# Optimization experiments

Measured on AMD Instinct MI355X. Metric: run time of the kernel, lower is better.

The kernel has to match this reference:

```python
"""Two-layer hybrid bidirectional encoder trunk with parallel head groups.

Each layer applies one combined input projection to the residual stream x (B, L, D_MODEL).
Its column blocks feed four token mixers that run side by side on the same input:
  A) GQA softmax attention with per-head RMS-normed q/k and 2-D axial rotary positions,
     swept in 128-query blocks;
  B) HGRN2 gated linear recurrence with state expansion and a per-layer forget lower bound
     (forward and backward scans, summed);
  C) Mamba-2 SSD with grouped B/C heads and a centred depthwise conv (forward and backward, summed);
  D) GLA linear attention with a low-rank data-dependent gate (forward and backward, summed).
Each branch output is multiplied by a SiLU gate path of its own width. The four branch outputs
are concatenated (D_INNER = 2 * D_MODEL) and sent through one output projection. Each layer ends
with DeepNorm post-LayerNorm: x <- LN(alpha * x + out).
Input x: (BATCH, SEQ, D_MODEL) float32.  Output: (BATCH, SEQ, D_MODEL).
"""
import math
import jax, jax.numpy as jnp
from jax import lax

D_MODEL = 1024
BATCH = 4
SEQ = 4096
DEPTH = 2

D_INNER = 2 * D_MODEL
GROUP_WIDTH = D_INNER // 4
GRID_W = 64

ATTN_HEADS = 8
ATTN_KV_HEADS = 2
ATTN_HEAD_DIM = GROUP_WIDTH // ATTN_HEADS
Q_BLOCK = 128
ROPE_THETA = 10000.0

HGRN_HEADS = 4
HGRN_WIDTH = GROUP_WIDTH
HGRN_HEAD_V = HGRN_WIDTH // HGRN_HEADS
HGRN_EXPAND = 128
HGRN_KEY_WIDTH = HGRN_HEADS * HGRN_EXPAND

SSD_HEADS = 8
SSD_HEAD_DIM = GROUP_WIDTH // SSD_HEADS
SSD_WIDTH = SSD_HEADS * SSD_HEAD_DIM
SSD_GROUPS = 2
SSD_STATE = 128
SSD_CONV_WIDTH = 5
SSD_CONV_CH = SSD_WIDTH + 2 * SSD_GROUPS * SSD_STATE
SSD_CHUNK = 128

GLA_HEADS = 4
GLA_WIDTH = GROUP_WIDTH
GLA_KEY_WIDTH = GLA_WIDTH // 2
GLA_HEAD_K = GLA_KEY_WIDTH // GLA_HEADS
GLA_HEAD_V = GLA_WIDTH // GLA_HEADS
GLA_GATE_RANK = 16
GLA_GATE_NORMALIZER = 16.0

LIN_CHUNK = 64

DEEPNORM_ALPHA = (2 * DEPTH) ** 0.25
DEEPNORM_BETA = (8 * DEPTH) ** -0.25

IN_SPLITS = (
    ATTN_HEADS * ATTN_HEAD_DIM, ATTN_KV_HEADS * ATTN_HEAD_DIM, ATTN_KV_HEADS * ATTN_HEAD_DIM, GROUP_WIDTH,
    HGRN_KEY_WIDTH, HGRN_KEY_WIDTH, HGRN_KEY_WIDTH, HGRN_WIDTH, HGRN_WIDTH,
    SSD_CONV_CH, SSD_HEADS, SSD_HEADS, SSD_WIDTH,
    GLA_KEY_WIDTH, GLA_KEY_WIDTH, GLA_WIDTH, GLA_GATE_RANK, GLA_GATE_RANK, GLA_WIDTH,
)
N_IN = sum(IN_SPLITS)


def rms_norm(x, gain, eps=1e-6):
    xf = x.astype(jnp.float32)
    y = xf * lax.rsqrt(jnp.mean(xf * xf, axis=-1, keepdims=True) + eps)
    return (y * gain.astype(jnp.float32)).astype(x.dtype)


def layer_norm(x, gain, bias, eps=1e-5):
    xf = x.astype(jnp.float32)
    mu = jnp.mean(xf, axis=-1, keepdims=True)
    xc = xf - mu
    var = jnp.mean(xc * xc, axis=-1, keepdims=True)
    return (xc * lax.rsqrt(var + eps) * gain.astype(jnp.float32) + bias.astype(jnp.float32)).astype(x.dtype)


def split_columns(h, sizes):
    cuts = []
    acc = 0
    for w in sizes[:-1]:
        acc += w
        cuts.append(acc)
    return jnp.split(h, cuts, axis=-1)


def flip_seq(t):
    return jnp.flip(t, axis=1)


def axial_rope_tables(n_tokens):
    rows = n_tokens // GRID_W
    row_pos = jnp.repeat(jnp.arange(rows, dtype=jnp.float32), GRID_W)
    col_pos = jnp.tile(jnp.arange(GRID_W, dtype=jnp.float32), rows)
    axis_dim = ATTN_HEAD_DIM // 2
    inv_freq = jnp.power(ROPE_THETA, -jnp.arange(0, axis_dim, 2, dtype=jnp.float32) / axis_dim)
    ang_r = row_pos[:, None] * inv_freq
    ang_c = col_pos[:, None] * inv_freq
    return (jnp.cos(ang_r), jnp.sin(ang_r), jnp.cos(ang_c), jnp.sin(ang_c))


def _rotate(x, cos, sin):
    x1, x2 = jnp.split(x, 2, axis=-1)
    cos = cos[None, :, None, :].astype(x.dtype)
    sin = sin[None, :, None, :].astype(x.dtype)
    return jnp.concatenate([x1 * cos - x2 * sin, x2 * cos + x1 * sin], axis=-1)


def apply_axial_rope(x, rope):
    cos_r, sin_r, cos_c, sin_c = rope
    x_row, x_col = jnp.split(x, 2, axis=-1)
    return jnp.concatenate([_rotate(x_row, cos_r, sin_r), _rotate(x_col, cos_c, sin_c)], axis=-1)


def attention_branch(q_raw, k_raw, v_raw, z, q_gain, k_gain, rope):
    Bsz, L, _ = q_raw.shape
    group = ATTN_HEADS // ATTN_KV_HEADS
    q = rms_norm(q_raw.reshape(Bsz, L, ATTN_HEADS, ATTN_HEAD_DIM), q_gain)
    k = rms_norm(k_raw.reshape(Bsz, L, ATTN_KV_HEADS, ATTN_HEAD_DIM), k_gain)
    v = v_raw.reshape(Bsz, L, ATTN_KV_HEADS, ATTN_HEAD_DIM)
    q = apply_axial_rope(q, rope)
    k = apply_axial_rope(k, rope)
    q = q.reshape(Bsz, L // Q_BLOCK, Q_BLOCK, ATTN_KV_HEADS, group, ATTN_HEAD_DIM).transpose(1, 0, 2, 3, 4, 5)
    scale = ATTN_HEAD_DIM ** -0.5

    def attend(q_blk):
        s = jnp.einsum('bqkgd,bskd->bkgqs', q_blk, k).astype(jnp.float32) * scale
        p = jax.nn.softmax(s, axis=-1).astype(v.dtype)
        return jnp.einsum('bkgqs,bskd->bqkgd', p, v)

    o = lax.map(attend, q)
    o = o.transpose(1, 0, 2, 3, 4, 5).reshape(Bsz, L, ATTN_HEADS * ATTN_HEAD_DIM)
    return o * jax.nn.silu(z)


def chunked_gated_scan(q, k, v, log_g):
    '''S_t = diag(exp(log_g_t)) S_{t-1} + k_t v_t^T ;  o_t = S_t^T q_t.
    q, k, log_g: (B, L, H, K); v: (B, L, H, V) -> o: (B, L, H, V).'''
    Bsz, L, H, K = q.shape
    V = v.shape[-1]
    n_chunks = L // LIN_CHUNK
    f32 = jnp.float32

    def to_chunks(t):
        return t.astype(f32).reshape(Bsz, n_chunks, LIN_CHUNK, H, t.shape[-1]).transpose(1, 0, 3, 2, 4)

    qc, kc, vc, gc = to_chunks(q), to_chunks(k), to_chunks(v), to_chunks(log_g)
    lower = jnp.tril(jnp.ones((LIN_CHUNK, LIN_CHUNK), bool))[:, :, None]

    def step(state, blk):
        qi, ki, vi, gi = blk
        b = jnp.cumsum(gi, axis=2)
        rel = jnp.where(lower, b[:, :, :, None, :] - b[:, :, None, :, :], -jnp.inf)
        scores = jnp.einsum('bhtk,bhsk,bhtsk->bhts', qi, ki, jnp.exp(rel))
        out = (jnp.einsum('bhts,bhsv->bhtv', scores, vi)
               + jnp.einsum('bhtk,bhkv->bhtv', qi * jnp.exp(b), state))
        b_end = b[:, :, -1:, :]
        state = (jnp.exp(b_end[:, :, 0, :])[..., None] * state
                 + jnp.einsum('bhsk,bhsv->bhkv', ki * jnp.exp(b_end - b), vi))
        return state, out

    state0 = jnp.zeros((Bsz, H, K, V), f32)
    _, out = lax.scan(step, state0, (qc, kc, vc, gc))
    return out.transpose(1, 0, 3, 2, 4).reshape(Bsz, L, H, V).astype(v.dtype)


def bidirectional_gated_scan(q, k_fwd, log_g_fwd, k_bwd, log_g_bwd, v):
    o_f = chunked_gated_scan(q, k_fwd, v, log_g_fwd)
    o_b = flip_seq(chunked_gated_scan(flip_seq(q), flip_seq(k_bwd), flip_seq(v), flip_seq(log_g_bwd)))
    return o_f + o_b


def hgrn2_branch(q_raw, f_fwd_raw, f_bwd_raw, i_raw, z, lower_bound, norm_gain):
    Bsz, L, _ = q_raw.shape
    key_shape = (Bsz, L, HGRN_HEADS, HGRN_EXPAND)
    q = jax.nn.silu(q_raw).reshape(key_shape) * (HGRN_EXPAND ** -0.5)
    v = i_raw.reshape(Bsz, L, HGRN_HEADS, HGRN_HEAD_V)
    lb = jnp.maximum(lower_bound.astype(jnp.float32), 0.0).reshape(HGRN_HEADS, HGRN_EXPAND)
    log_lb = jnp.log(lb)
    log_1m_lb = jnp.log1p(-lb)

    def forget(f_raw):
        f = f_raw.astype(jnp.float32).reshape(key_shape)
        log_f = jnp.logaddexp(log_lb, log_1m_lb + jax.nn.log_sigmoid(f))
        one_minus_f = jnp.exp(log_1m_lb + jax.nn.log_sigmoid(-f))
        return one_minus_f, log_f

    k_f, g_f = forget(f_fwd_raw)
    k_b, g_b = forget(f_bwd_raw)
    o = bidirectional_gated_scan(q, k_f, g_f, k_b, g_b, v).reshape(Bsz, L, HGRN_WIDTH)
    return rms_norm(o, norm_gain) * jax.nn.silu(z)


def segsum(a):
    T = a.shape[-1]
    ae = jnp.broadcast_to(a[..., None], a.shape + (T,))
    cs = jnp.cumsum(jnp.where(jnp.tril(jnp.ones((T, T), bool), -1), ae, 0.0), axis=-2)
    return jnp.where(jnp.tril(jnp.ones((T, T), bool)), cs, -jnp.inf)


def ssd_scan(x, dt, a_coef, b_in, c_in):
    '''h_t = exp(dt_t A) h_{t-1} + dt_t B_t x_t^T ; y_t = h_t^T C_t  (chunked SSD form).
    x: (B,L,H,P), dt: (B,L,H) f32, a_coef: (H,) negative, b_in/c_in: (B,L,G,N) -> (B,L,H,P) f32.'''
    Bsz, L, H, P = x.shape
    G, N = b_in.shape[-2], b_in.shape[-1]
    R = H // G
    C = SSD_CHUNK
    nc = L // C
    f32 = jnp.float32
    xdt = (x.astype(f32) * dt[..., None]).reshape(Bsz, nc, C, G, R, P)
    a = (dt * a_coef).reshape(Bsz, nc, C, H).transpose(0, 1, 3, 2)
    a_cs = jnp.cumsum(a, axis=-1)
    bc = b_in.astype(f32).reshape(Bsz, nc, C, G, N)
    cc = c_in.astype(f32).reshape(Bsz, nc, C, G, N)
    decay_in = jnp.exp(segsum(a)).reshape(Bsz, nc, G, R, C, C)
    cb = jnp.einsum('bclgn,bcsgn->bcgls', cc, bc)
    y_diag = jnp.einsum('bcgls,bcgrls,bcsgrp->bclgrp', cb, decay_in, xdt)
    decay_to_end = jnp.exp(a_cs[..., -1:] - a_cs).reshape(Bsz, nc, G, R, C)
    states = jnp.einsum('bclgn,bcgrl,bclgrp->bcgrpn', bc, decay_to_end, xdt)
    states = jnp.concatenate([jnp.zeros_like(states[:, :1]), states], axis=1)
    chunk_a = jnp.pad(a_cs[..., -1].transpose(0, 2, 1), ((0, 0), (0, 0), (1, 0)))
    decay_chunk = jnp.exp(segsum(chunk_a)).reshape(Bsz, G, R, nc + 1, nc + 1)
    states = jnp.einsum('bgrzc,bcgrpn->bzgrpn', decay_chunk, states)[:, :-1]
    y_off = jnp.einsum('bclgn,bcgrpn,bcgrl->bclgrp', cc, states, jnp.exp(a_cs).reshape(Bsz, nc, G, R, C))
    return (y_diag + y_off).reshape(Bsz, L, H, P)


def centred_depthwise_conv(u, w, b):
    width, ch = w.shape
    y = lax.conv_general_dilated(u, w[:, None, :].astype(u.dtype), window_strides=(1,),
                                 padding=[((width - 1) // 2, width // 2)],
                                 dimension_numbers=('NWC', 'WIO', 'NWC'),
                                 feature_group_count=ch)
    return y + b.astype(u.dtype)


def ssd_branch(xbc, dt_fwd_raw, dt_bwd_raw, z, conv_w, conv_b, dt_bias, a_log, d_skip, norm_gain):
    Bsz, L, _ = xbc.shape
    f32 = jnp.float32
    u = jax.nn.silu(centred_depthwise_conv(xbc, conv_w, conv_b))
    xs, b_in, c_in = jnp.split(u, [SSD_WIDTH, SSD_WIDTH + SSD_GROUPS * SSD_STATE], axis=-1)
    xs = xs.reshape(Bsz, L, SSD_HEADS, SSD_HEAD_DIM)
    b_in = b_in.reshape(Bsz, L, SSD_GROUPS, SSD_STATE)
    c_in = c_in.reshape(Bsz, L, SSD_GROUPS, SSD_STATE)
    dt_f = jax.nn.softplus(dt_fwd_raw.astype(f32) + dt_bias[0].astype(f32))
    dt_b = jax.nn.softplus(dt_bwd_raw.astype(f32) + dt_bias[1].astype(f32))
    a_f = -jnp.exp(a_log[0].astype(f32))
    a_b = -jnp.exp(a_log[1].astype(f32))
    y_f = ssd_scan(xs, dt_f, a_f, b_in, c_in)
    y_b = flip_seq(ssd_scan(flip_seq(xs), flip_seq(dt_b), a_b, flip_seq(b_in), flip_seq(c_in)))
    y = y_f + y_b + d_skip.astype(f32)[:, None] * xs.astype(f32)
    y = y.reshape(Bsz, L, SSD_WIDTH).astype(z.dtype)
    return rms_norm(y * jax.nn.silu(z), norm_gain)


def gla_branch(q_raw, k_raw, v_raw, gk_fwd_low, gk_bwd_low, z, gk_w2, gk_b, norm_gain):
    Bsz, L, _ = q_raw.shape
    key_shape = (Bsz, L, GLA_HEADS, GLA_HEAD_K)
    q = q_raw.reshape(key_shape) * (GLA_HEAD_K ** -0.5)
    k = k_raw.reshape(key_shape)
    v = v_raw.reshape(Bsz, L, GLA_HEADS, GLA_HEAD_V)

    def log_gate(low, w2, b2):
        gk = jnp.einsum('bsr,rk->bsk', low, w2) + b2
        return (jax.nn.log_sigmoid(gk.astype(jnp.float32)) / GLA_GATE_NORMALIZER).reshape(key_shape)

    g_f = log_gate(gk_fwd_low, gk_w2[0], gk_b[0])
    g_b = log_gate(gk_bwd_low, gk_w2[1], gk_b[1])
    o = bidirectional_gated_scan(q, k, g_f, k, g_b, v)
    o = rms_norm(o, norm_gain).reshape(Bsz, L, GLA_WIDTH)
    return o * jax.nn.silu(z)


def setup_inputs(seed: int = 0) -> dict:
    key = jax.random.key(seed)
    ks = jax.random.split(key, 20)
    f32 = jnp.float32

    def nrm(k, shape, scale):
        return jax.random.normal(k, shape, f32) * scale

    x = nrm(ks[0], (BATCH, SEQ, D_MODEL), 1.0)
    w_in = nrm(ks[1], (DEPTH, D_MODEL, N_IN), D_MODEL ** -0.5)
    attn_q_norm = 1.0 + nrm(ks[2], (DEPTH, ATTN_HEAD_DIM), 0.02)
    attn_k_norm = 1.0 + nrm(ks[3], (DEPTH, ATTN_HEAD_DIM), 0.02)
    hgrn_lb_logits = nrm(ks[4], (DEPTH, HGRN_KEY_WIDTH), 0.1)
    hgrn_norm = 1.0 + nrm(ks[5], (DEPTH, HGRN_WIDTH), 0.02)
    ssd_conv_w = nrm(ks[6], (DEPTH, SSD_CONV_WIDTH, SSD_CONV_CH), SSD_CONV_WIDTH ** -0.5)
    ssd_conv_b = nrm(ks[7], (DEPTH, SSD_CONV_CH), 0.02)
    dt0 = jnp.exp(jax.random.uniform(ks[8], (DEPTH, 2, SSD_HEADS), f32,
                                     minval=math.log(1e-3), maxval=math.log(1e-1)))
    ssd_dt_bias = dt0 + jnp.log(-jnp.expm1(-dt0))
    ssd_a_log = jnp.log(jax.random.uniform(ks[9], (DEPTH, 2, SSD_HEADS), f32, minval=1.0, maxval=16.0))
    ssd_d = 1.0 + nrm(ks[10], (DEPTH, SSD_HEADS), 0.02)
    ssd_norm = 1.0 + nrm(ks[11], (DEPTH, SSD_WIDTH), 0.02)
    gla_gk_w2 = nrm(ks[12], (DEPTH, 2, GLA_GATE_RANK, GLA_KEY_WIDTH), GLA_GATE_RANK ** -0.5)
    gla_gk_b = nrm(ks[13], (DEPTH, 2, GLA_KEY_WIDTH), 0.02)
    gla_norm = 1.0 + nrm(ks[14], (DEPTH, GLA_HEAD_V), 0.02)
    w_out = nrm(ks[15], (DEPTH, D_INNER, D_MODEL), (D_INNER ** -0.5) * DEEPNORM_BETA)
    ln_g = 1.0 + nrm(ks[16], (DEPTH, D_MODEL), 0.02)
    ln_b = nrm(ks[17], (DEPTH, D_MODEL), 0.02)
    return {'x': x, 'w_in': w_in, 'attn_q_norm': attn_q_norm, 'attn_k_norm': attn_k_norm,
            'hgrn_lb_logits': hgrn_lb_logits, 'hgrn_norm': hgrn_norm,
            'ssd_conv_w': ssd_conv_w, 'ssd_conv_b': ssd_conv_b, 'ssd_dt_bias': ssd_dt_bias,
            'ssd_a_log': ssd_a_log, 'ssd_d': ssd_d, 'ssd_norm': ssd_norm,
            'gla_gk_w2': gla_gk_w2, 'gla_gk_b': gla_gk_b, 'gla_norm': gla_norm,
            'w_out': w_out, 'ln_g': ln_g, 'ln_b': ln_b}


def reference(x, w_in, attn_q_norm, attn_k_norm, hgrn_lb_logits, hgrn_norm,
              ssd_conv_w, ssd_conv_b, ssd_dt_bias, ssd_a_log, ssd_d, ssd_norm,
              gla_gk_w2, gla_gk_b, gla_norm, w_out, ln_g, ln_b):
    L = x.shape[1]
    rope = axial_rope_tables(L)
    lower_bounds = jnp.cumsum(jax.nn.softmax(hgrn_lb_logits.astype(jnp.float32), axis=0), axis=0)
    lower_bounds = lower_bounds - lower_bounds[0]
    for i in range(DEPTH):
        h = jnp.einsum('bsd,dn->bsn', x, w_in[i])
        (a_q, a_k, a_v, a_z,
         h_q, h_ff, h_fb, h_i, h_z,
         s_xbc, s_dtf, s_dtb, s_z,
         g_q, g_k, g_v, g_lf, g_lb, g_z) = split_columns(h, IN_SPLITS)
        y_a = attention_branch(a_q, a_k, a_v, a_z, attn_q_norm[i], attn_k_norm[i], rope)
        y_h = hgrn2_branch(h_q, h_ff, h_fb, h_i, h_z, lower_bounds[i], hgrn_norm[i])
        y_s = ssd_branch(s_xbc, s_dtf, s_dtb, s_z, ssd_conv_w[i], ssd_conv_b[i],
                         ssd_dt_bias[i], ssd_a_log[i], ssd_d[i], ssd_norm[i])
        y_g = gla_branch(g_q, g_k, g_v, g_lf, g_lb, g_z, gla_gk_w2[i], gla_gk_b[i], gla_norm[i])
        mixed = jnp.concatenate([y_a.astype(x.dtype), y_h.astype(x.dtype),
                                 y_s.astype(x.dtype), y_g.astype(x.dtype)], axis=-1)
        out = jnp.einsum('bsn,nd->bsd', mixed, w_out[i])
        x = layer_norm(DEEPNORM_ALPHA * x + out, ln_g[i], ln_b[i])
    return x
```

## Files before the change

kernel.hip:

```cpp
#include <hip/hip_runtime.h>
#include <hip/hip_cooperative_groups.h>
#include <stdint.h>
#include <stdio.h>
namespace cg = cooperative_groups;

#ifndef ONE_LAUNCH
#define ONE_LAUNCH 1
#endif

#ifndef PH_MASK
#define PH_MASK 0xFFF
#endif
#ifndef PROBE_ST
#define PROBE_ST -1
#endif
#ifndef PROBE_REP
#define PROBE_REP 0
#endif
#ifndef PROBE_PHMAX
#define PROBE_PHMAX 0
#endif
#ifndef PROBE_PHMIN
#define PROBE_PHMIN 0
#endif
#ifndef PROBE_TYPE
#define PROBE_TYPE -1
#endif
#ifndef PROBE_LO
#define PROBE_LO 0
#endif
#ifndef PROBE_HI
#define PROBE_HI 100000
#endif
#define DEV __device__ __forceinline__
typedef unsigned short bf16_t;
typedef short bf16x8 __attribute__((ext_vector_type(8)));
typedef float f32x16 __attribute__((ext_vector_type(16)));
typedef unsigned u32x4 __attribute__((ext_vector_type(4)));
typedef float f32x4 __attribute__((ext_vector_type(4)));

constexpr int NT = 512;
constexpr int T_ALL = 16384, TH = 8192, SEQ = 4096, DM = 1024, NPAD = 7168, DI = 2048, NIN = 6960;
constexpr int A_Q = 0, A_K = 512, A_V = 640, A_Z = 768, H_Q = 1280, H_FF = 1792, H_FB = 2304, H_I = 2816, H_Z = 3328,
              S_X = 3840, S_Z = 4864, G_Q = 5376, G_K = 5632, G_V = 5888, G_Z = 6400, SM0 = 6912;
constexpr size_t OFF_CTRL = 0, OFF_TAB = 65536, OFF_XB = 131072;
constexpr size_t OFF_WIN = OFF_XB + (size_t)T_ALL * DM * 2;
constexpr size_t OFF_WOUT = OFF_WIN + (size_t)NPAD * DM * 2;
constexpr size_t OFF_H = OFF_WOUT + (size_t)DM * DI * 2;
constexpr size_t OFF_SMALL = OFF_H + (size_t)TH * NPAD * 2;
constexpr size_t OFF_OBUF = OFF_SMALL + (size_t)TH * 48 * 4;
constexpr size_t OFF_VT = OFF_OBUF + (size_t)6 * TH * 512 * 2;
constexpr size_t OFF_DB = OFF_VT + (size_t)2 * 2 * 64 * SEQ * 2;
constexpr int NSEG = 8, SLEN = 64 / NSEG;
constexpr size_t OFF_MIXED = OFF_DB + (size_t)64 * NSEG * 128 * 4;
constexpr size_t OFF_SB0 = OFF_MIXED, OFF_SB1 = OFF_SB0 + (size_t)16 * NSEG * 16384 * 2, OFF_SB2 = OFF_SB1 + (size_t)16 * NSEG * 8192 * 2;
constexpr size_t OFF_U = OFF_SB2 + (size_t)32 * NSEG * 8192 * 2;
constexpr size_t OFF_G = OFF_U + (size_t)TH * 1024 * 2;
constexpr size_t WS_END = (OFF_G + (size_t)TH * 512 * 2 > OFF_MIXED + (size_t)TH * DI * 2) ? (OFF_G + (size_t)TH * 512 * 2) : (OFF_MIXED + (size_t)TH * DI * 2);
static_assert(OFF_MIXED + (size_t)TH * DI * 2 <= WS_END, "MIXED must fit");
static_assert(WS_END <= 268435456, "workspace");
constexpr size_t CTRL_BYTES = 65536;
constexpr int CTR_WORD0 = 4096;
constexpr int LDS_BYTES = 148480;
constexpr float LOG2E = 1.4426950408889634f;
constexpr float QSCALE = 0.125f * LOG2E;
constexpr float DN_ALPHA = 1.4142135623730951f;
constexpr int NPHASE = 23;
constexpr int ATT_SPLIT = 256;

struct Params {
  const float* x; const float* w_in; const float* q_gain; const float* k_gain; const float* lb_logits; const float* hgrn_norm;
  const float* conv_w; const float* conv_b; const float* dt_bias; const float* a_log; const float* ssd_d; const float* ssd_norm;
  const float* gk_w2; const float* gk_b; const float* gla_norm; const float* w_out; const float* ln_g; const float* ln_b;
  float* out; unsigned char* ws;
  int phase_begin, phase_end;
};
#define GAS __attribute__((address_space(1)))
struct ParamsG {
  GAS const float* x; GAS const float* w_in; GAS const float* q_gain; GAS const float* k_gain; GAS const float* lb_logits; GAS const float* hgrn_norm;
  GAS const float* conv_w; GAS const float* conv_b; GAS const float* dt_bias; GAS const float* a_log; GAS const float* ssd_d; GAS const float* ssd_norm;
  GAS const float* gk_w2; GAS const float* gk_b; GAS const float* gla_norm; GAS const float* w_out; GAS const float* ln_g; GAS const float* ln_b;
  GAS float* out; GAS unsigned char* ws;
};

DEV void lds_barrier() { asm volatile("s_waitcnt lgkmcnt(0)" ::: "memory"); __builtin_amdgcn_s_barrier(); asm volatile("" ::: "memory"); }
DEV int launder(int v) { asm volatile("" : "+v"(v)); return v; }
DEV float bf2f(bf16_t v) { return __uint_as_float(((unsigned)v) << 16); }
DEV bf16_t f2bf(float f) { unsigned u = __float_as_uint(f); u += 0x7fffu + ((u >> 16) & 1u); return (bf16_t)(u >> 16); }
typedef __bf16 bf16x2_t __attribute__((ext_vector_type(2)));
typedef float f32x2_t __attribute__((ext_vector_type(2)));
DEV unsigned pk2(float lo, float hi) { const f32x2_t f = {lo, hi}; const bf16x2_t b = __builtin_convertvector(f, bf16x2_t); return __builtin_bit_cast(unsigned, b); }
DEV float fsigmoid(float x) { return 1.f / (1.f + __expf(-x)); }
DEV float fsilu(float x) { return x / (1.f + __expf(-x)); }
DEV unsigned cvtpk(float lo, float hi) { return pk2(lo, hi); }
DEV float ex2(float x) { return __builtin_amdgcn_exp2f(x); }
DEV float lg2(float x) { return __builtin_amdgcn_logf(x); }
DEV float frcp(float x) { return __builtin_amdgcn_rcpf(x); }
DEV float lo16(unsigned u) { return __uint_as_float(u << 16); }
DEV float hi16(unsigned u) { return __uint_as_float(u & 0xffff0000u); }
DEV int rowoff(int reg, int h) { return (reg & 3) + 8 * (reg >> 2) + 4 * h; }
DEV f32x16 zero16() { f32x16 z;
#pragma unroll
  for (int i = 0; i < 16; ++i) z[i] = 0.f; return z; }

template <int KD>
DEV void mma32(f32x16& acc, const bf16_t* a, int lda, const bf16_t* b, int ldb, int lane) {
  const int r = lane & 31, h = lane >> 5;
  const bf16_t* ap = a + r * lda + 8 * h;
  const bf16_t* bp = b + r * ldb + 8 * h;
#pragma unroll 4
  for (int k = 0; k < KD; k += 16) {
    bf16x8 av = *(const bf16x8*)(ap + k);
    bf16x8 bv = *(const bf16x8*)(bp + k);
    acc = __builtin_amdgcn_mfma_f32_32x32x16_bf16(av, bv, acc, 0, 0, 0);
  }
}

DEV int orig_col(int n) {
  if (n < 4864) return n;
  if (n < 6400) return n + 16;
  if (n < 6912) return n + 48;
  if (n < 6928) return n - 2048;
  if (n < 6960) return n - 512;
  return -1;
}

DEV void convert_weights(const ParamsG& p, int l, int which, unsigned char* smem) {
  float* s = (float*)smem;
  const int tid = launder(threadIdx.x);
  const float* win = (const float*)(p.w_in + (size_t)l * DM * NIN);
  const float* wout = (const float*)(p.w_out + (size_t)l * DI * DM);
  bf16_t* wint = (bf16_t*)(p.ws + OFF_WIN);
  bf16_t* woutt = (bf16_t*)(p.ws + OFF_WOUT);
  const int n_in_tiles = (NPAD / 64) * (DM / 64);
  const int n_out_tiles = (DM / 64) * (DI / 64);
  const int it_lo = (which & 1) ? 0 : n_in_tiles, it_hi = (which & 2) ? (n_in_tiles + n_out_tiles) : n_in_tiles;
  for (int it = it_lo + blockIdx.x; it < it_hi; it += gridDim.x) {
    lds_barrier();
    if (it < n_in_tiles) {
      const int n0 = (it / 16) * 64, k0 = (it % 16) * 64;
#pragma unroll
      for (int e = 0; e < 8; ++e) {
        const int idx = e * NT + tid, kk = idx >> 6, nn = idx & 63;
        const int oc = orig_col(n0 + nn);
        s[kk * 65 + nn] = (oc >= 0) ? win[(size_t)(k0 + kk) * NIN + oc] : 0.f;
      }
      lds_barrier();
      const int n = tid >> 3, kc = (tid & 7) * 8;
      uint4 o;
      o.x = pk2(s[(kc + 0) * 65 + n], s[(kc + 1) * 65 + n]); o.y = pk2(s[(kc + 2) * 65 + n], s[(kc + 3) * 65 + n]);
      o.z = pk2(s[(kc + 4) * 65 + n], s[(kc + 5) * 65 + n]); o.w = pk2(s[(kc + 6) * 65 + n], s[(kc + 7) * 65 + n]);
      *(uint4*)(wint + (size_t)(n0 + n) * DM + k0 + kc) = o;
    } else {
      const int j = it - n_in_tiles;
      const int n0 = (j / 32) * 64, k0 = (j % 32) * 64;
#pragma unroll
      for (int e = 0; e < 8; ++e) {
        const int idx = e * NT + tid, kk = idx >> 6, nn = idx & 63;
        s[kk * 65 + nn] = wout[(size_t)(k0 + kk) * DM + n0 + nn];
      }
      lds_barrier();
      const int n = tid >> 3, kc = (tid & 7) * 8;
      uint4 o;
      o.x = pk2(s[(kc + 0) * 65 + n], s[(kc + 1) * 65 + n]); o.y = pk2(s[(kc + 2) * 65 + n], s[(kc + 3) * 65 + n]);
      o.z = pk2(s[(kc + 4) * 65 + n], s[(kc + 5) * 65 + n]); o.w = pk2(s[(kc + 6) * 65 + n], s[(kc + 7) * 65 + n]);
      *(uint4*)(woutt + (size_t)(n0 + n) * DI + k0 + kc) = o;
    }
  }
  lds_barrier();
}

DEV void fsincos(float x, float& s, float& c) {
  const float k = rintf(x * 0.63661977236758134308f);
  float r = fmaf(-k, 1.5707855225e+00f, x);
  r = fmaf(-k, 1.0804273188e-05f, r);
  r = fmaf(-k, 6.0770999344e-11f, r);
  const float r2 = r * r;
  float ps = fmaf(r2, 2.7557319224e-06f, -1.9841269841e-04f);
  ps = fmaf(ps, r2, 8.3333333333e-03f); ps = fmaf(ps, r2, -1.6666666667e-01f);
  const float sinr = fmaf(ps * r2, r, r);
  float pc = fmaf(r2, -2.7557319224e-07f, 2.4801587302e-05f);
  pc = fmaf(pc, r2, -1.3888888889e-03f); pc = fmaf(pc, r2, 4.1666666667e-02f); pc = fmaf(pc, r2, -0.5f);
  const float cosr = fmaf(pc, r2, 1.0f);
  const int q = ((int)k) & 3;
  if (q == 0) { s = sinr; c = cosr; }
  else if (q == 1) { s = cosr; c = -sinr; }
  else if (q == 2) { s = -sinr; c = -cosr; }
  else { s = -cosr; c = sinr; }
}

DEV void phase_pro(const ParamsG& p, unsigned char* smem) {
  const int tid = launder(threadIdx.x);
  const size_t gtid = (size_t)blockIdx.x * NT + tid, gsz = (size_t)gridDim.x * NT;
  const float4* x4 = (const float4*)p.x;
  uint4* xb4 = (uint4*)(p.ws + OFF_XB);
  for (size_t i = gtid; i < (size_t)T_ALL * DM / 8; i += gsz) {
    const float4 a = x4[2 * i], b = x4[2 * i + 1];
    uint4 o; o.x = pk2(a.x, a.y); o.y = pk2(a.z, a.w); o.z = pk2(b.x, b.y); o.w = pk2(b.z, b.w);
    xb4[i] = o;
  }
  if (blockIdx.x == 0) {
    float2* tab = (float2*)(p.ws + OFF_TAB);
    for (int i = tid; i < 64 * 16; i += NT) {
      const int pos = i >> 4, fi = i & 15;
      const float invf = exp2f(-(float)fi * (13.287712379549449f / 16.0f));
      const float ang = (float)pos * invf;
      float sn, cs; fsincos(ang, sn, cs);
      tab[i] = make_float2(cs, sn);
    }
  }
}

namespace pg8 {
#define PG8_LAS __attribute__((address_space(3)))
typedef unsigned short bf16_t;
typedef short bf16x8 __attribute__((ext_vector_type(8)));
typedef float f32x4 __attribute__((ext_vector_type(4)));
typedef unsigned u32x4 __attribute__((ext_vector_type(4)));
constexpr int BM = 256, BK = 64, HALF = 128, HTB = HALF * BK * 2  , STAGE_BYTES = 8 * HTB, NXCD = 8, WGM = 8;

__host__ __device__ __forceinline__ int lds_byte(int r, int c) { const int st = (r >> 4) * 2 + (c >> 5), rr = r & 15, cc = c & 31, ob = rr * 64 + cc * 2; return st * 1024 + (ob ^ (((ob >> 9) & 1) << 5)); }
__host__ __device__ __forceinline__ void stage_rc(int b, int& R, int& C) { const int st = b / 1024, sb = b % 1024, swz = sb ^ (((sb >> 9) & 1) << 5); R = (st >> 1) * 16 + swz / 64; C = (st & 1) * 32 + (swz % 64) / 2; }
__host__ __device__ __forceinline__ int perm32(int rho) { const int n = rho >> 4, i = rho & 15; return 8 * (i >> 2) + 4 * n + (i & 3); }

struct Unit { int pm, pn; };
struct Gemm { const bf16_t* A; const bf16_t* Bt; int M, N, K; };

__device__ __forceinline__ unsigned cvt_pk_bf16(float lo, float hi) { unsigned r; asm volatile("v_cvt_pk_bf16_f32 %0, %1, %2" : "=v"(r) : "v"(lo), "v"(hi)); return r; }

struct XcdOrder {
    int rpx, nN, x, c, ncu, skew;
    __device__ void init(int M, int N, int skew_ = 0) { rpx = (M / BM) / NXCD; nN = N / BM; x = blockIdx.x & 7; c = blockIdx.x >> 3; ncu = gridDim.x >> 3; skew = skew_; }
    __device__ bool next(int i, Unit& u) const {
        const int total = rpx * nN, full = (total / ncu) * ncu;
        int j = c + i * ncu;
        if (skew > 0 && j >= full) { const int cc = c - skew; j = (cc >= 0 && i == total / ncu) ? full + cc : total; }
        if (j >= total) return false; u.pm = rpx * x + (j % rpx); u.pn = j / rpx; return true; }
    __device__ __forceinline__ void a_ready(const Unit&) const {}
    __device__ __forceinline__ void done(const Unit&) const {}
};
struct EpiIn {
    static constexpr bool PERM = true, AFTER_DRAIN = false;
    bf16_t* O; int ldc; float* small; int small_pn;
    __device__ __forceinline__ void operator()(const f32x4 (&acc)[2][2][4][2], const Unit& u, int wr, int wc, int fr, int fq) const {
        const int row0 = u.pm * BM + wr * 64 + fr, col0 = u.pn * BM + wc * 32 + 8 * fq;
        if (u.pn == small_pn) {
            const int c = wc * 32 + 8 * fq;
            if (c < 48) {
#pragma unroll
                for (int ai = 0; ai < 2; ++ai)
#pragma unroll
                    for (int m = 0; m < 4; ++m) { float* rp = small + (size_t)(row0 + ai * HALF + m * 16) * 48 + c; *(f32x4*)rp = acc[ai][0][m][0]; *(f32x4*)(rp + 4) = acc[ai][0][m][1]; }
            }
            return;
        }
        const int act = (u.pn == 5 || u.pn == 6) ? 1 : ((u.pn == 21) ? 2 : 0);
#pragma unroll
        for (int ai = 0; ai < 2; ++ai)
#pragma unroll
            for (int m = 0; m < 4; ++m) { bf16_t* rowp = O + (size_t)(row0 + ai * HALF + m * 16) * ldc + col0;
#pragma unroll
                for (int bj = 0; bj < 2; ++bj) { f32x4 v0 = acc[ai][bj][m][0], v1 = acc[ai][bj][m][1];
                    if (act == 1) {
#pragma unroll
                        for (int e = 0; e < 4; ++e) {
                            v0[e] = v0[e] * __builtin_amdgcn_rcpf(1.f + __builtin_amdgcn_exp2f(fminf(-v0[e] * 1.4426950408889634f, 80.f))) * 0.08838834764831845f;
                            v1[e] = v1[e] * __builtin_amdgcn_rcpf(1.f + __builtin_amdgcn_exp2f(fminf(-v1[e] * 1.4426950408889634f, 80.f))) * 0.08838834764831845f; }
                    } else if (act == 2) { v0 = v0 * 0.125f; v1 = v1 * 0.125f; }
                    u32x4 w; w.x = cvt_pk_bf16(v0[0], v0[1]); w.y = cvt_pk_bf16(v0[2], v0[3]); w.z = cvt_pk_bf16(v1[0], v1[1]); w.w = cvt_pk_bf16(v1[2], v1[3]);
                    *(u32x4*)(rowp + bj * HALF) = w; } }
    }
};
struct EpiOut {
    static constexpr bool PERM = true, AFTER_DRAIN = false;
    const float* X; float* Y; int ldc; float alpha;
    __device__ __forceinline__ void operator()(const f32x4 (&acc)[2][2][4][2], const Unit& u, int wr, int wc, int fr, int fq) const {
        const int row0 = u.pm * BM + wr * 64 + fr, col0 = u.pn * BM + wc * 32 + 8 * fq;
#pragma unroll
        for (int ai = 0; ai < 2; ++ai)
#pragma unroll
            for (int m = 0; m < 4; ++m) { const size_t off = (size_t)(row0 + ai * HALF + m * 16) * ldc + col0;
#pragma unroll
                for (int bj = 0; bj < 2; ++bj) { const f32x4 x0 = *(const f32x4*)(X + off + bj * HALF), x1 = *(const f32x4*)(X + off + bj * HALF + 4);
                    *(f32x4*)(Y + off + bj * HALF) = x0 * alpha + acc[ai][bj][m][0]; *(f32x4*)(Y + off + bj * HALF + 4) = x1 * alpha + acc[ai][bj][m][1]; } }
    }
};

template <class Epi, class Sched, bool ALIGN_EPI = false, bool SP2 = false>
__device__ __forceinline__ void gemm_phase(PG8_LAS unsigned char* lds, const Gemm g, const Sched& S, const Epi& E) {
    const int tid = launder((int)threadIdx.x), wid = __builtin_amdgcn_readfirstlane(tid >> 6), lane = tid & 63, wr = wid >> 2, wc = wid & 3, fr = lane & 15, fq = lane >> 4;
    const int K = g.K, nt = K / BK;
    unsigned voffA[2], voffB[2];
#pragma unroll
    for (int i = 0; i < 2; ++i) { int R, C; stage_rc(tid * 16 + i * 8192, R, C); const int Rb = Epi::PERM ? ((R & ~31) + perm32(R & 31)) : R;
        voffA[i] = (unsigned)(R * K + C) * 2u; voffB[i] = (unsigned)(Rb * K + C) * 2u; }
    const size_t kstep = (size_t)(BK * 2);
    const size_t hstep = (size_t)HALF * K * 2;
    const size_t tstep = 2 * hstep;
    const unsigned ldsw = (unsigned)wid * 1024u;
    const int aoff = lds_byte(wr * 64 + fr, fq * 8), boff = lds_byte(wc * 32 + fr, fq * 8);
#define PG8_SA(b, h) (((b) * 2 + (h)) * HTB)
#define PG8_SB(b, h) ((4 + (b) * 2 + (h)) * HTB)
#define PG8_STAGE(bufoff, gbase, voff) do { _Pragma("unroll") for (int _i = 0; _i < 2; ++_i) \
        __builtin_amdgcn_global_load_lds((const unsigned*)((const char*)(gbase) + (voff)[_i]), (PG8_LAS unsigned*)(lds + (bufoff) + ldsw + _i * 8192), 16, 0, 0); } while (0)
#define PG8_LDA(dst, b, h) do { _Pragma("unroll") for (int m = 0; m < 4; ++m) _Pragma("unroll") for (int k = 0; k < 2; ++k) dst[m][k] = *(const PG8_LAS bf16x8*)(lds + PG8_SA(b, h) + aoff + m * 2048 + k * 1024); } while (0)
#define PG8_LDB(dst, b, h) do { _Pragma("unroll") for (int n = 0; n < 2; ++n) _Pragma("unroll") for (int k = 0; k < 2; ++k) dst[n][k] = *(const PG8_LAS bf16x8*)(lds + PG8_SB(b, h) + boff + n * 2048 + k * 1024); } while (0)
#define PG8_MMA(ai, bj, At, Bt) do { __builtin_amdgcn_s_setprio(1); _Pragma("unroll") for (int m = 0; m < 4; ++m) _Pragma("unroll") for (int n = 0; n < 2; ++n) _Pragma("unroll") for (int k = 0; k < 2; ++k) \
        acc[ai][bj][m][n] = __builtin_amdgcn_mfma_f32_16x16x32_bf16(Bt[n][k], At[m][k], acc[ai][bj][m][n], 0, 0, 0); __builtin_amdgcn_s_setprio(0); } while (0)
#define PG8_WAIT_V(n) asm volatile("s_waitcnt vmcnt(" #n ")" ::: "memory")
#define PG8_WAIT_L(n) asm volatile("s_waitcnt lgkmcnt(" #n ")" ::: "memory")
#define PG8_BAR __builtin_amdgcn_s_barrier()
#define PG8_SCHED __builtin_amdgcn_sched_barrier(0)
    Unit cur, nxt; int ui = 0;
    if (!S.next(0, cur)) return;
    f32x4 acc[2][2][4][2];
#pragma unroll
    for (int a = 0; a < 2; ++a)
#pragma unroll
        for (int b = 0; b < 2; ++b)
#pragma unroll
            for (int m = 0; m < 4; ++m)
#pragma unroll
                for (int n = 0; n < 2; ++n) acc[a][b][m][n] = (f32x4){0.f, 0.f, 0.f, 0.f};
    bf16x8 At[4][2], B0[2][2], B1[2][2];
    const char* cA = (const char*)g.A + (size_t)cur.pm * tstep; const char* cB = (const char*)g.Bt + (size_t)cur.pn * tstep;
    S.a_ready(cur);
    if constexpr (SP2) {
        PG8_STAGE(PG8_SB(0, 0), cB, voffB); PG8_STAGE(PG8_SB(0, 1), cB + hstep, voffB); PG8_STAGE(PG8_SA(0, 0), cA, voffA); PG8_STAGE(PG8_SA(0, 1), cA + hstep, voffA);
        if (wr == 1) PG8_BAR;
        PG8_WAIT_V(2); PG8_BAR;
        PG8_STAGE(PG8_SB(1, 0), cB + kstep, voffB); PG8_STAGE(PG8_SA(1, 0), cA + kstep, voffA); PG8_STAGE(PG8_SB(1, 1), cB + hstep + kstep, voffB);
        PG8_WAIT_V(6); PG8_BAR;
    } else {
        PG8_STAGE(PG8_SB(0, 0), cB, voffB); PG8_STAGE(PG8_SA(0, 0), cA, voffA); PG8_STAGE(PG8_SB(0, 1), cB + hstep, voffB); PG8_STAGE(PG8_SA(0, 1), cA + hstep, voffA);
        if (wr == 1) PG8_BAR;
        PG8_WAIT_V(4); PG8_BAR;
        PG8_STAGE(PG8_SB(1, 0), cB + kstep, voffB); PG8_STAGE(PG8_SA(1, 0), cA + kstep, voffA); PG8_STAGE(PG8_SB(1, 1), cB + hstep + kstep, voffB);
        PG8_WAIT_V(6); PG8_BAR;
    }
    for (;;) {
        const bool has_next = S.next(ui + 1, nxt);
        const char* nA = has_next ? (const char*)g.A + (size_t)nxt.pm * tstep : cA; const char* nB = has_next ? (const char*)g.Bt + (size_t)nxt.pn * tstep : cB;
        for (int t = 0; t < nt; t += 2) {
            const bool last = (t == nt - 2);
            const char* a1 = cA + (size_t)(t + 1) * kstep;
            const char* a2 = last ? nA : cA + (size_t)(t + 2) * kstep; const char* b2 = last ? nB : cB + (size_t)(t + 2) * kstep;
            const char* a3 = a2 + kstep; const char* b3 = b2 + kstep;
            if (last && has_next) S.a_ready(nxt);
            if constexpr (SP2) {
            PG8_LDB(B0, 0, 0); PG8_LDB(B1, 0, 1); PG8_SCHED; PG8_LDA(At, 0, 0); PG8_STAGE(PG8_SA(1, 1), a1 + hstep, voffA);
            PG8_WAIT_V(8); PG8_WAIT_L(0); PG8_BAR; PG8_MMA(0, 0, At, B0); PG8_MMA(0, 1, At, B1); PG8_BAR; PG8_SCHED;
            PG8_LDA(At, 0, 1); PG8_STAGE(PG8_SB(0, 0), b2, voffB); PG8_STAGE(PG8_SB(0, 1), b2 + hstep, voffB); PG8_STAGE(PG8_SA(0, 0), a2, voffA);
            PG8_WAIT_V(8); PG8_WAIT_L(0); PG8_BAR; PG8_MMA(1, 0, At, B0); PG8_MMA(1, 1, At, B1); PG8_BAR; PG8_SCHED;
            PG8_LDB(B0, 1, 0); PG8_LDB(B1, 1, 1); PG8_SCHED; PG8_LDA(At, 1, 0); PG8_STAGE(PG8_SA(0, 1), a2 + hstep, voffA);
            PG8_WAIT_V(8); PG8_WAIT_L(0); PG8_BAR; PG8_MMA(0, 0, At, B0); PG8_MMA(0, 1, At, B1); PG8_BAR; PG8_SCHED;
            PG8_LDA(At, 1, 1); PG8_STAGE(PG8_SB(1, 0), b3, voffB); PG8_STAGE(PG8_SB(1, 1), b3 + hstep, voffB); PG8_STAGE(PG8_SA(1, 0), a3, voffA);
            PG8_WAIT_V(8); PG8_WAIT_L(0); PG8_BAR; PG8_MMA(1, 0, At, B0); PG8_MMA(1, 1, At, B1); PG8_BAR; PG8_SCHED;
            } else {
            PG8_LDB(B0, 0, 0); PG8_SCHED; PG8_LDA(At, 0, 0); PG8_STAGE(PG8_SA(1, 1), a1 + hstep, voffA);
            PG8_WAIT_L(8); PG8_BAR; PG8_WAIT_L(0); PG8_MMA(0, 0, At, B0); PG8_BAR; PG8_SCHED;
            PG8_LDB(B1, 0, 1); PG8_STAGE(PG8_SB(0, 0), b2, voffB);
            PG8_BAR; PG8_WAIT_L(0); PG8_MMA(0, 1, At, B1); PG8_BAR;
            PG8_LDA(At, 0, 1); PG8_STAGE(PG8_SA(0, 0), a2, voffA);
            PG8_BAR; PG8_WAIT_L(0); PG8_MMA(1, 0, At, B0); PG8_BAR; PG8_SCHED;
            PG8_STAGE(PG8_SB(0, 1), b2 + hstep, voffB);
            PG8_WAIT_V(6); PG8_BAR; PG8_MMA(1, 1, At, B1); PG8_BAR;
            PG8_LDB(B0, 1, 0); PG8_SCHED; PG8_LDA(At, 1, 0); PG8_STAGE(PG8_SA(0, 1), a2 + hstep, voffA);
            PG8_WAIT_L(8); PG8_BAR; PG8_WAIT_L(0); PG8_MMA(0, 0, At, B0); PG8_BAR; PG8_SCHED;
            PG8_LDB(B1, 1, 1); PG8_STAGE(PG8_SB(1, 0), b3, voffB);
            PG8_BAR; PG8_WAIT_L(0); PG8_MMA(0, 1, At, B1); PG8_BAR;
            PG8_LDA(At, 1, 1); PG8_STAGE(PG8_SA(1, 0), a3, voffA);
            PG8_BAR; PG8_WAIT_L(0); PG8_MMA(1, 0, At, B0); PG8_BAR; PG8_SCHED;
            PG8_STAGE(PG8_SB(1, 1), b3 + hstep, voffB);
            PG8_WAIT_V(6); PG8_BAR; PG8_MMA(1, 1, At, B1); PG8_BAR;
            }
        }
        if constexpr (ALIGN_EPI) { if (wr == 0) PG8_BAR; }
        if constexpr (!Epi::AFTER_DRAIN) { E(acc, cur, wr, wc, fr, fq); S.done(cur); }
        if (!has_next) break;
#pragma unroll
        for (int a = 0; a < 2; ++a)
#pragma unroll
            for (int b = 0; b < 2; ++b)
#pragma unroll
                for (int m = 0; m < 4; ++m)
#pragma unroll
                    for (int n = 0; n < 2; ++n) acc[a][b][m][n] = (f32x4){0.f, 0.f, 0.f, 0.f};
        cur = nxt; cA = nA; cB = nB; ++ui;
        if constexpr (ALIGN_EPI) { if (wr == 1) PG8_BAR; }
    }
    PG8_WAIT_V(0);
    if constexpr (!ALIGN_EPI) { if (wr == 0) PG8_BAR; }
    PG8_BAR;
    if constexpr (Epi::AFTER_DRAIN) { E.fused(acc, cur, wr, wc, fr, fq, lds, wid, lane); S.done(cur); }
#undef PG8_SA
#undef PG8_SB
#undef PG8_STAGE
#undef PG8_LDA
#undef PG8_LDB
#undef PG8_MMA
#undef PG8_WAIT_V
#undef PG8_WAIT_L
#undef PG8_BAR
#undef PG8_SCHED
}
}

DEV void phase_inproj(const ParamsG& p, int l, int hf, int skew, unsigned char* smem) {
  pg8::Gemm g{(const bf16_t*)(p.ws + OFF_XB) + (size_t)hf * TH * DM, (const bf16_t*)(p.ws + OFF_WIN), TH, NPAD, DM};
  pg8::XcdOrder S; S.init(TH, NPAD, skew);
  pg8::EpiIn E{(bf16_t*)(p.ws + OFF_H), NPAD, (float*)(p.ws + OFF_SMALL), SM0 / 256};
  pg8::gemm_phase<pg8::EpiIn, pg8::XcdOrder, true, true>((PG8_LAS unsigned char*)smem, g, S, E);
}

DEV void phase_outproj(const ParamsG& p, int l, int hf, unsigned char* smem) {
  pg8::Gemm g{(const bf16_t*)(p.ws + OFF_MIXED), (const bf16_t*)(p.ws + OFF_WOUT), TH, DM, DI};
  pg8::XcdOrder S; S.init(TH, DM);
  const float* xin = (const float*)(((l == 0) ? p.x : (GAS const float*)p.out) + (size_t)hf * TH * DM);
  pg8::EpiOut E{xin, (float*)(p.out + (size_t)hf * TH * DM), DM, DN_ALPHA};
  pg8::gemm_phase<pg8::EpiOut, pg8::XcdOrder, true, true>((PG8_LAS unsigned char*)smem, g, S, E);
}

DEV void phase_ln(const ParamsG& p, int l, int hf) {
  const int tid = launder(threadIdx.x), lane = tid & 63, w = tid >> 6;
  const float* g = (const float*)(p.ln_g + l * DM); const float* b = (const float*)(p.ln_b + l * DM);
  bf16_t* xb = (bf16_t*)(p.ws + OFF_XB);
  for (int r0 = (blockIdx.x * 8 + w) * 4; r0 < TH; r0 += gridDim.x * 32) {
    f32x4 v[4][4];
#pragma unroll
    for (int i = 0; i < 4; ++i)
#pragma unroll
      for (int j = 0; j < 4; ++j) v[i][j] = ((const f32x4*)(p.out + (size_t)(hf * TH + r0 + i) * DM))[j * 64 + lane];
    f32x4 gg[4], bb[4];
#pragma unroll
    for (int j = 0; j < 4; ++j) { gg[j] = ((const f32x4*)g)[j * 64 + lane]; bb[j] = ((const f32x4*)b)[j * 64 + lane]; }
#pragma unroll
    for (int i = 0; i < 4; ++i) {
      const int row = hf * TH + r0 + i;
      float sm = 0.f;
#pragma unroll
      for (int j = 0; j < 4; ++j) sm += (v[i][j][0] + v[i][j][1]) + (v[i][j][2] + v[i][j][3]);
#pragma unroll
      for (int o = 32; o >= 1; o >>= 1) sm += __shfl_xor(sm, o);
      const float mu = sm * (1.f / DM);
      float q = 0.f;
#pragma unroll
      for (int j = 0; j < 4; ++j) { const f32x4 d = v[i][j] - mu; q += (d[0] * d[0] + d[1] * d[1]) + (d[2] * d[2] + d[3] * d[3]); }
#pragma unroll
      for (int o = 32; o >= 1; o >>= 1) q += __shfl_xor(q, o);
      const float rstd = rsqrtf(q * (1.f / DM) + 1e-5f);
#pragma unroll
      for (int j = 0; j < 4; ++j) {
        const f32x4 o = (v[i][j] - mu) * rstd * gg[j] + bb[j];
        ((f32x4*)(p.out + (size_t)row * DM))[j * 64 + lane] = o;
        if (l == 0) *(uint2*)(xb + (size_t)row * DM + (j * 64 + lane) * 4) = make_uint2(pk2(o[0], o[1]), pk2(o[2], o[3]));
      }
    }
  }
}

DEV void attn_item(const ParamsG& p, int l, int item, unsigned char* smem) {
  const int tid = launder(threadIdx.x), lane = tid & 63, w = tid >> 6, r = lane & 31, h = lane >> 5;
  const int qt = item & 15, head = (item >> 4) & 7, bl = item >> 7;
  const int kvh = head >> 2;
  bf16_t* Hh = (bf16_t*)(p.ws + OFF_H);
  const bf16_t* VT = (const bf16_t*)(p.ws + OFF_VT);
  const size_t rowbase = (size_t)bl * SEQ;
  float mq = fabsf(p.q_gain[l * 64 + lane]), mk = fabsf(p.k_gain[l * 64 + lane]);
#pragma unroll
  for (int o = 32; o >= 1; o >>= 1) { mq = fmaxf(mq, __shfl_xor(mq, o)); mk = fmaxf(mk, __shfl_xor(mk, o)); }
  const float M2 = 8.f * mq * mk * LOG2E * 1.01f;
  const int qrow = qt * 256 + w * 32 + r;
  const bf16_t* qp = Hh + (rowbase + qrow) * NPAD + A_Q + head * 64 + 8 * h;
  bf16x8 qf[4];
#pragma unroll
  for (int ks = 0; ks < 4; ++ks) qf[ks] = *(const bf16x8*)(qp + ks * 16);
  f32x16 o0 = zero16(), o1 = zero16();
  f32x2_t lsum2 = {0.f, 0.f};
  const int srow = tid >> 3, sch = (tid & 7) * 8;
  const bf16_t* kp = Hh + (rowbase + srow) * NPAD + A_K + kvh * 64 + sch;
  const bf16_t* vp = VT + ((size_t)((bl * 2 + kvh) * 64 + srow)) * SEQ + sch;
  union PB { bf16x8 v; unsigned u[4]; };
  auto qk = [&](int st, f32x16& s0, f32x16& s1) __attribute__((always_inline)) {
    const bf16_t* sK = (const bf16_t*)(smem + st * 18432);
#pragma unroll
    for (int i = 0; i < 16; ++i) { s0[i] = -M2; s1[i] = -M2; }
#pragma unroll
    for (int ks = 0; ks < 4; ++ks) {
      const bf16x8 a0 = *(const bf16x8*)(sK + r * 72 + ks * 16 + 8 * h);
      const bf16x8 a1 = *(const bf16x8*)(sK + (32 + r) * 72 + ks * 16 + 8 * h);
      s0 = __builtin_amdgcn_mfma_f32_32x32x16_bf16(a0, qf[ks], s0, 0, 0, 0);
      s1 = __builtin_amdgcn_mfma_f32_32x32x16_bf16(a1, qf[ks], s1, 0, 0, 0);
    }
  };
  auto soft = [&](f32x16& s0, f32x16& s1, PB (&pb)[2][2]) __attribute__((always_inline)) {
#pragma unroll
    for (int i = 0; i < 16; ++i) { s0[i] = __builtin_amdgcn_exp2f(s0[i]); s1[i] = __builtin_amdgcn_exp2f(s1[i]); lsum2 += (f32x2_t){s0[i], s1[i]}; }
#pragma unroll
    for (int s = 0; s < 2; ++s)
#pragma unroll
      for (int j = 0; j < 4; ++j) {
        pb[0][s].u[j] = pk2(s0[8 * s + 2 * j], s0[8 * s + 2 * j + 1]);
        pb[1][s].u[j] = pk2(s1[8 * s + 2 * j], s1[8 * s + 2 * j + 1]);
      }
  };
  auto pv = [&](int st, const PB (&pb)[2][2]) __attribute__((always_inline)) {
    const bf16_t* sV = (const bf16_t*)(smem + st * 18432 + 9216);
#pragma unroll
    for (int kt2 = 0; kt2 < 2; ++kt2)
#pragma unroll
      for (int s = 0; s < 2; ++s) {
        const int kb = kt2 * 32 + 16 * s + 4 * h;
        union { bf16x8 v; uint2 u[2]; } a0, a1;
        a0.u[0] = *(const uint2*)(sV + r * 72 + kb); a0.u[1] = *(const uint2*)(sV + r * 72 + kb + 8);
        a1.u[0] = *(const uint2*)(sV + (32 + r) * 72 + kb); a1.u[1] = *(const uint2*)(sV + (32 + r) * 72 + kb + 8);
        o0 = __builtin_amdgcn_mfma_f32_32x32x16_bf16(a0.v, pb[kt2][s].v, o0, 0, 0, 0);
        o1 = __builtin_amdgcn_mfma_f32_32x32x16_bf16(a1.v, pb[kt2][s].v, o1, 0, 0, 0);
      }
  };
  auto compute2 = [&](int sta, int stb) __attribute__((always_inline)) {
    f32x16 sa0, sa1, sb0, sb1; PB pa[2][2], pbb[2][2];
    qk(sta, sa0, sa1); qk(stb, sb0, sb1);
    soft(sa0, sa1, pa); pv(sta, pa);
    soft(sb0, sb1, pbb); pv(stb, pbb);
  };
  constexpr int NKT = SEQ / 64;
  auto sstore = [&](int st, const u32x4& kk, const u32x4& vv) __attribute__((always_inline)) {
    *(u32x4*)(smem + st * 18432 + srow * 144 + sch * 2) = kk;
    *(u32x4*)(smem + st * 18432 + 9216 + srow * 144 + sch * 2) = vv;
  };
  u32x4 k0 = *(const u32x4*)kp, v0 = *(const u32x4*)vp;
  u32x4 k1 = *(const u32x4*)(kp + (size_t)64 * NPAD), v1 = *(const u32x4*)(vp + 64);
  sstore(0, k0, v0); sstore(1, k1, v1);
  k0 = *(const u32x4*)(kp + (size_t)2 * 64 * NPAD); v0 = *(const u32x4*)(vp + 2 * 64);
  k1 = *(const u32x4*)(kp + (size_t)3 * 64 * NPAD); v1 = *(const u32x4*)(vp + 3 * 64);
  lds_barrier();
  for (int kt = 0; kt < NKT; kt += 4) {
    sstore(2, k0, v0); sstore(3, k1, v1);
    if (kt + 4 < NKT) {
      k0 = *(const u32x4*)(kp + (size_t)(kt + 4) * 64 * NPAD); v0 = *(const u32x4*)(vp + (kt + 4) * 64);
      k1 = *(const u32x4*)(kp + (size_t)(kt + 5) * 64 * NPAD); v1 = *(const u32x4*)(vp + (kt + 5) * 64);
    }
    compute2(0, 1);
    lds_barrier();
    if (kt + 4 < NKT) {
      sstore(0, k0, v0); sstore(1, k1, v1);
      if (kt + 6 < NKT) {
        k0 = *(const u32x4*)(kp + (size_t)(kt + 6) * 64 * NPAD); v0 = *(const u32x4*)(vp + (kt + 6) * 64);
        k1 = *(const u32x4*)(kp + (size_t)(kt + 7) * 64 * NPAD); v1 = *(const u32x4*)(vp + (kt + 7) * 64);
      }
    }
    compute2(2, 3);
    lds_barrier();
  }
  float lsum = lsum2[0] + lsum2[1];
  lsum += __shfl_xor(lsum, 32);
  const float inv = 1.f / lsum;
  const bf16_t* zp = Hh + (rowbase + qrow) * NPAD + A_Z + head * 64;
  bf16_t* op = Hh + (rowbase + qrow) * NPAD + A_Q + head * 64;
#pragma unroll
  for (int dt = 0; dt < 2; ++dt)
#pragma unroll
    for (int g = 0; g < 4; ++g) {
      const int d0 = dt * 32 + 8 * g + 4 * h;
      const uint2 zz = *(const uint2*)(zp + d0);
      const float z0 = bf2f((bf16_t)(zz.x & 0xffff)), z1 = bf2f((bf16_t)(zz.x >> 16)), z2 = bf2f((bf16_t)(zz.y & 0xffff)), z3 = bf2f((bf16_t)(zz.y >> 16));
      const f32x16& oo = dt ? o1 : o0;
      uint2 ov;
      ov.x = pk2(oo[4 * g + 0] * inv * fsilu(z0), oo[4 * g + 1] * inv * fsilu(z1));
      ov.y = pk2(oo[4 * g + 2] * inv * fsilu(z2), oo[4 * g + 3] * inv * fsilu(z3));
      *(uint2*)(op + d0) = ov;
    }
  lds_barrier();
}

constexpr int L_QT = 0, L_KT = 17408, L_QC = 34816, L_KHT = 52224, L_VT = 70656, L_ST = 89088,
              L_D = 123904, L_TOT = 124416, L_ACS = 128512, L_DT = 129024;

template <int K, int V> struct ScanGeom {
  static constexpr int KP = K + 8;
  static constexpr int NS = (K / 32) * (V / 32) / 8;
};

template <int K, int V>
DEV void scan_write_state(unsigned char* smem, const f32x16* S, int w, int lane) {
  constexpr int KP = K + 8, NS = ScanGeom<K, V>::NS, NVT = V / 32;
  bf16_t* sST = (bf16_t*)(smem + L_ST);
  const int c = lane & 31, h = lane >> 5;
#pragma unroll
  for (int i = 0; i < NS; ++i) {
    const int tile = w * NS + i, kt = tile / NVT, nt = tile % NVT;
#pragma unroll
    for (int g = 0; g < 4; ++g) {
      uint2 o; o.x = pk2(S[i][4 * g + 0], S[i][4 * g + 1]); o.y = pk2(S[i][4 * g + 2], S[i][4 * g + 3]);
      *(uint2*)(sST + (nt * 32 + c) * KP + kt * 32 + 8 * g + 4 * h) = o;
    }
  }
}

template <int K, int V, bool SSDM>
DEV void scan_core(unsigned char* smem, f32x16* S, bf16_t* orow0, int dir, int w, int lane, bool do_out, const float* sAcs) {
  constexpr int KP = K + 8, NS = ScanGeom<K, V>::NS, NVT = V / 32, NOT = 2 * NVT;
  const bf16_t* sQt = (const bf16_t*)(smem + L_QT); const bf16_t* sKt = (const bf16_t*)(smem + L_KT);
  const bf16_t* sQc = (const bf16_t*)(smem + L_QC); const bf16_t* sKhT = (const bf16_t*)(smem + L_KHT);
  const bf16_t* sVT = (const bf16_t*)(smem + L_VT);
  const bf16_t* sST = (const bf16_t*)(smem + L_ST); const float* sD = (const float*)(smem + L_D);
  const int c = lane & 31, h = lane >> 5;
  if (do_out && w < NOT) {
    const int tt = w / NVT, nt = w % NVT;
    f32x16 acc = zero16();
#pragma unroll
    for (int st = 0; st < 2; ++st) {
      if (st <= tt) {
        f32x16 pt = zero16();
        mma32<K>(pt, sKt + st * 32 * KP, KP, sQt + tt * 32 * KP, KP, lane);
        const int tau = tt * 32 + c;
        const float at = SSDM ? sAcs[tau] : 0.f;
#pragma unroll
        for (int reg = 0; reg < 16; ++reg) {
          const int sig = st * 32 + rowoff(reg, h);
          float v = pt[reg];
          if (SSDM) v *= ex2(at - sAcs[sig]);
          pt[reg] = (sig <= tau) ? v : 0.f;
        }
#pragma unroll
        for (int s2 = 0; s2 < 2; ++s2) {
          union { bf16x8 v; unsigned u[4]; } pa;
#pragma unroll
          for (int j = 0; j < 4; ++j) pa.u[j] = pk2(pt[8 * s2 + 2 * j], pt[8 * s2 + 2 * j + 1]);
          const int kb = st * 32 + 16 * s2 + 4 * h;
          union { bf16x8 v; uint2 u[2]; } vb;
          vb.u[0] = *(const uint2*)(sVT + (nt * 32 + c) * 72 + kb); vb.u[1] = *(const uint2*)(sVT + (nt * 32 + c) * 72 + kb + 8);
          acc = __builtin_amdgcn_mfma_f32_32x32x16_bf16(pa.v, vb.v, acc, 0, 0, 0);
        }
      }
    }
    mma32<K>(acc, sQc + tt * 32 * KP, KP, sST + nt * 32 * KP, KP, lane);
    {
      const int l1 = lane & 1, l2 = (lane >> 1) & 1;
#pragma unroll
      for (int g = 0; g < 4; ++g) {
        const float a0 = acc[4 * g], a1 = acc[4 * g + 1], a2 = acc[4 * g + 2], a3 = acc[4 * g + 3];
        const float n0 = __builtin_bit_cast(float, __builtin_amdgcn_update_dpp(0, __builtin_bit_cast(int, a0), 0xB1, 0xF, 0xF, false));
        const float n1 = __builtin_bit_cast(float, __builtin_amdgcn_update_dpp(0, __builtin_bit_cast(int, a1), 0xB1, 0xF, 0xF, false));
        const float n2 = __builtin_bit_cast(float, __builtin_amdgcn_update_dpp(0, __builtin_bit_cast(int, a2), 0xB1, 0xF, 0xF, false));
        const float n3 = __builtin_bit_cast(float, __builtin_amdgcn_update_dpp(0, __builtin_bit_cast(int, a3), 0xB1, 0xF, 0xF, false));
        const unsigned A = l1 ? pk2(n1, a1) : pk2(a0, n0);
        const unsigned B = l1 ? pk2(n3, a3) : pk2(a2, n2);
        const unsigned send = l2 ? A : B, keep = l2 ? B : A;
        const unsigned recv = (unsigned)__builtin_amdgcn_update_dpp(0, (int)send, 0x4E, 0xF, 0xF, false);
        const int tau = tt * 32 + 8 * g + 4 * h + 2 * l2 + l1;
        const int tok = dir ? (63 - tau) : tau;
        *(uint2*)(orow0 + (size_t)tok * 512 + nt * 32 + 4 * (c >> 2)) = l2 ? make_uint2(recv, keep) : make_uint2(keep, recv);
      }
    }
  }
#pragma unroll
  for (int i = 0; i < NS; ++i) {
    const int tile = w * NS + i, kt = tile / NVT, nt = tile % NVT;
#pragma unroll
    for (int reg = 0; reg < 16; ++reg) S[i][reg] *= sD[kt * 32 + rowoff(reg, h)];
    mma32<64>(S[i], sKhT + kt * 32 * 72, 72, sVT + nt * 32 * 72, 72, lane);
  }
}

template <int K, int V>
DEV void state_store(bf16_t* buf, const f32x16* S, int w, int lane) {
  constexpr int NS = ScanGeom<K, V>::NS, NVT = V / 32;
  const int c = lane & 31, h = lane >> 5;
#pragma unroll
  for (int i = 0; i < NS; ++i) {
    const int tile = w * NS + i, kt = tile / NVT, nt = tile % NVT;
#pragma unroll
    for (int reg = 0; reg < 16; ++reg) buf[(kt * 32 + rowoff(reg, h)) * V + nt * 32 + c] = f2bf(S[i][reg]);
  }
}
template <int K, int V>
DEV void state_load(const float* buf, f32x16* S, int w, int lane) {
  constexpr int NS = ScanGeom<K, V>::NS, NVT = V / 32;
  const int c = lane & 31, h = lane >> 5;
#pragma unroll
  for (int i = 0; i < NS; ++i) {
    const int tile = w * NS + i, kt = tile / NVT, nt = tile % NVT;
#pragma unroll
    for (int reg = 0; reg < 16; ++reg) S[i][reg] = buf[(kt * 32 + rowoff(reg, h)) * V + nt * 32 + c];
  }
}

template <int K, int V>
DEV void state_combine(const bf16_t* ubase, int ustride, const float* dbase, int seg, f32x16* S, int w, int lane) {
  constexpr int NS = ScanGeom<K, V>::NS, NVT = V / 32;
  const int c = lane & 31, h = lane >> 5;
  for (int j = 0; j < seg; ++j) {
    const bf16_t* buf = ubase + (size_t)j * ustride;
    const float* dj = dbase + j * 128;
    float u[NS][16]; f32x4 dv[NS][4];
#pragma unroll
    for (int i = 0; i < NS; ++i) {
      const int tile = w * NS + i, kt = tile / NVT, nt = tile % NVT;
#pragma unroll
      for (int g = 0; g < 4; ++g) dv[i][g] = *(const f32x4*)(dj + kt * 32 + 8 * g + 4 * h);
#pragma unroll
      for (int reg = 0; reg < 16; ++reg) u[i][reg] = bf2f(buf[(kt * 32 + rowoff(reg, h)) * V + nt * 32 + c]);
    }
#pragma unroll
    for (int i = 0; i < NS; ++i)
#pragma unroll
      for (int reg = 0; reg < 16; ++reg) S[i][reg] = (j > 0 ? dv[i][reg >> 2][reg & 3] * S[i][reg] : 0.f) + u[i][reg];
  }
}

#define PACK8_LO(v) (u32x4){((v)[0] & 0xffffu) | ((v)[1] << 16), ((v)[2] & 0xffffu) | ((v)[3] << 16), ((v)[4] & 0xffffu) | ((v)[5] << 16), ((v)[6] & 0xffffu) | ((v)[7] << 16)}
#define PACK8_HI(v) (u32x4){((v)[0] >> 16) | ((v)[1] & 0xffff0000u), ((v)[2] >> 16) | ((v)[3] & 0xffff0000u), ((v)[4] >> 16) | ((v)[5] & 0xffff0000u), ((v)[6] >> 16) | ((v)[7] & 0xffff0000u)}
#define CVT8(f) (u32x4){pk2((f)[0], (f)[1]), pk2((f)[2], (f)[3]), pk2((f)[4], (f)[5]), pk2((f)[6], (f)[7])}


DEV void hgrn_item(const ParamsG& p, int l, int it, int seg, int mode, unsigned char* smem) {
  const int bl = it >> 3, head = (it >> 1) & 3, dir = it & 1;
  const bool do_out = (mode == 3);
  constexpr int K = 128, V = 128, KPW = 68;
  const int tid = launder(threadIdx.x), lane = tid & 63, w = tid >> 6;
  const int cp = tid & 63, tg = tid >> 6, ch0 = 2 * cp;
  const bf16_t* Hh = (const bf16_t*)(p.ws + OFF_H);
  bf16_t* OB = (bf16_t*)(p.ws + OFF_OBUF) + (size_t)(0 * 2 + dir) * TH * 512;
  const size_t rowbase = (size_t)bl * SEQ;
  float lb0 = 0.f, lb1 = 0.f;
  if (l > 0) {
    lb0 = fsigmoid(p.lb_logits[512 + head * 128 + ch0] - p.lb_logits[head * 128 + ch0]);
    lb1 = fsigmoid(p.lb_logits[512 + head * 128 + ch0 + 1] - p.lb_logits[head * 128 + ch0 + 1]);
  }
  const float om0 = 1.f - lb0, om1 = 1.f - lb1;
  const int fbase = dir ? H_FB : H_FF;
  unsigned* sQt = (unsigned*)(smem + L_QT); unsigned* sKt = (unsigned*)(smem + L_KT); unsigned* sQc = (unsigned*)(smem + L_QC);
  bf16_t* sKhT = (bf16_t*)(smem + L_KHT); bf16_t* sVT = (bf16_t*)(smem + L_VT);
  float* sD = (float*)(smem + L_D); float* sTot = (float*)(smem + L_TOT);
  f32x16 S[2]; S[0] = zero16(); S[1] = zero16();
  bf16_t* sbuf = (bf16_t*)(p.ws + OFF_SB0) + ((size_t)it * NSEG + seg) * 16384;
  if (do_out) state_combine<K, V>((const bf16_t*)(p.ws + OFF_SB0) + (size_t)it * NSEG * 16384, 16384, (const float*)(p.ws + OFF_DB) + (size_t)it * NSEG * 128, seg, S, w, lane);
  float dlog0 = 0.f, dlog1 = 0.f;
  unsigned pf[8], qq[8], vv[8];
  float g0[8], g1[8], kx0[8], kx1[8];
  auto gloadA = [&](int cidx) __attribute__((always_inline)) {
    const int chunk = dir ? (63 - cidx) : cidx;
#pragma unroll
    for (int i = 0; i < 8; ++i) {
      const int tau = 8 * tg + i;
      const int tok = chunk * 64 + (dir ? (63 - tau) : tau);
      pf[i] = ((const unsigned*)(Hh + (rowbase + tok) * NPAD + head * 128 + fbase))[cp];
    }
  };
  auto gloadB = [&](int cidx) __attribute__((always_inline)) {
    const int chunk = dir ? (63 - cidx) : cidx;
#pragma unroll
    for (int i = 0; i < 8; ++i) {
      const int tau = 8 * tg + i;
      const int tok = chunk * 64 + (dir ? (63 - tau) : tau);
      const unsigned* rp = (const unsigned*)(Hh + (rowbase + tok) * NPAD + head * 128) + cp;
      vv[i] = rp[H_I / 2];
      qq[i] = do_out ? rp[H_Q / 2] : 0u;
    }
  };
  auto stage1 = [&]() __attribute__((always_inline)) {
    float r0 = 0.f, r1 = 0.f;
#pragma unroll
    for (int i = 0; i < 8; ++i) {
      const float e0 = ex2(fminf(-lo16(pf[i]) * LOG2E, 80.f)), e1 = ex2(fminf(-hi16(pf[i]) * LOG2E, 80.f));
      const float s0 = frcp(1.f + e0), s1 = frcp(1.f + e1);
      r0 += lg2(lb0 + om0 * s0); r1 += lg2(lb1 + om1 * s1);
      g0[i] = r0; g1[i] = r1;
      kx0[i] = om0 * e0 * s0; kx1[i] = om1 * e1 * s1;
    }
    *(float2*)(sTot + tg * 128 + ch0) = make_float2(r0, r1);
  };
  gloadA(seg * SLEN); gloadB(seg * SLEN);
  stage1();
  if (SLEN > 1) gloadA(seg * SLEN + 1);
  for (int ci = 0; ci < SLEN; ++ci) {
    const int cidx = seg * SLEN + ci;
    const int chunk = dir ? (63 - cidx) : cidx;
    lds_barrier();
    float off0 = 0.f, off1 = 0.f, ref0 = 0.f, ref1 = 0.f, be0 = 0.f, be1 = 0.f;
#pragma unroll
    for (int j = 0; j < 8; ++j) {
      const float2 t = *(const float2*)(sTot + j * 128 + ch0);
      if (j < tg) { off0 += t.x; off1 += t.y; }
      if (j < 4) { ref0 += t.x; ref1 += t.y; }
      be0 += t.x; be1 += t.y;
    }
    dlog0 += be0; dlog1 += be1;
    const float eref0 = ex2(ref0), eref1 = ex2(ref1), ebr0 = ex2(be0 - ref0), ebr1 = ex2(be1 - ref1);
    const float d0 = off0 - ref0, d1 = off1 - ref1;
    float kh0[8], kh1[8];
#pragma unroll
    for (int i = 0; i < 8; ++i) {
      const int tau = 8 * tg + i;
      const float E0 = ex2(g0[i] + d0), E1 = ex2(g1[i] + d1);
      const float kt0 = kx0[i] * frcp(E0), kt1 = kx1[i] * frcp(E1);
      if (do_out) {
        const float qt0 = lo16(qq[i]) * E0, qt1 = hi16(qq[i]) * E1;
        sQt[tau * KPW + cp] = pk2(qt0, qt1);
        sKt[tau * KPW + cp] = pk2(kt0, kt1);
        sQc[tau * KPW + cp] = pk2(qt0 * eref0, qt1 * eref1);
      }
      kh0[i] = kt0 * ebr0; kh1[i] = kt1 * ebr1;
    }
    *(u32x4*)(sKhT + ch0 * 72 + 8 * tg) = CVT8(kh0);
    *(u32x4*)(sKhT + (ch0 + 1) * 72 + 8 * tg) = CVT8(kh1);
    *(u32x4*)(sVT + ch0 * 72 + 8 * tg) = PACK8_LO(vv);
    *(u32x4*)(sVT + (ch0 + 1) * 72 + 8 * tg) = PACK8_HI(vv);
    if (tg == 0) *(float2*)(sD + ch0) = make_float2(ex2(be0), ex2(be1));
    if (do_out) scan_write_state<K, V>(smem, S, w, lane);
    if (ci + 1 < SLEN) gloadB(cidx + 1);
    lds_barrier();
    scan_core<K, V, false>(smem, S, OB + (rowbase + (size_t)chunk * 64) * 512 + head * 128, dir, w, lane, do_out, nullptr);
    if (ci + 1 < SLEN) { stage1(); if (ci + 2 < SLEN) gloadA(cidx + 2); }
  }
  if (!do_out) {
    state_store<K, V>(sbuf, S, w, lane);
    if (tg == 0) *(float2*)((float*)(p.ws + OFF_DB) + ((size_t)it * NSEG + seg) * 128 + ch0) = make_float2(ex2(dlog0), ex2(dlog1));
  }
  lds_barrier();
}

DEV void gla_item(const ParamsG& p, int l, int it, int seg, int mode, unsigned char* smem) {
  const int j16 = it - 16, bl = j16 >> 3, head = (j16 >> 1) & 3, dir = j16 & 1;
  const bool do_out = (mode == 3);
  constexpr int K = 64, V = 128, KPW = 36;
  const int tid = launder(threadIdx.x), lane = tid & 63, w = tid >> 6;
  const int cp = tid & 31, tg = tid >> 5, ch0 = 2 * cp;
  const int vp2 = tid & 63, vg = tid >> 6;
  const bf16_t* Hh = (const bf16_t*)(p.ws + OFF_H);
  const bf16_t* Gb = (const bf16_t*)(p.ws + OFF_G);
  bf16_t* OB = (bf16_t*)(p.ws + OFF_OBUF) + (size_t)(2 * 2 + dir) * TH * 512;
  const size_t rowbase = (size_t)bl * SEQ;
  unsigned* sQt = (unsigned*)(smem + L_QT); unsigned* sKt = (unsigned*)(smem + L_KT); unsigned* sQc = (unsigned*)(smem + L_QC);
  bf16_t* sKhT = (bf16_t*)(smem + L_KHT); bf16_t* sVT = (bf16_t*)(smem + L_VT);
  float* sD = (float*)(smem + L_D); float* sTot = (float*)(smem + L_TOT);
  f32x16 S[1]; S[0] = zero16();
  bf16_t* sbuf = (bf16_t*)(p.ws + OFF_SB1) + ((size_t)j16 * NSEG + seg) * 8192;
  if (do_out) state_combine<K, V>((const bf16_t*)(p.ws + OFF_SB1) + (size_t)j16 * NSEG * 8192, 8192, (const float*)(p.ws + OFF_DB) + (size_t)it * NSEG * 128, seg, S, w, lane);
  float dlog0 = 0.f, dlog1 = 0.f;
  unsigned pg[4];
  float g0[4], g1[4]; unsigned kk[4], qq[4], vv[8];
  auto gloadA = [&](int cidx) __attribute__((always_inline)) {
    const int chunk = dir ? (63 - cidx) : cidx;
#pragma unroll
    for (int i = 0; i < 4; ++i) {
      const int tau = 4 * tg + i;
      const int tok = chunk * 64 + (dir ? (63 - tau) : tau);
      pg[i] = ((const unsigned*)(Gb + (rowbase + tok) * 512 + dir * 256 + head * 64))[cp];
    }
  };
  auto gloadB = [&](int cidx) __attribute__((always_inline)) {
    const int chunk = dir ? (63 - cidx) : cidx;
#pragma unroll
    for (int i = 0; i < 4; ++i) {
      const int tau = 4 * tg + i;
      const int tok = chunk * 64 + (dir ? (63 - tau) : tau);
      const unsigned* rp = (const unsigned*)(Hh + (rowbase + tok) * NPAD + head * 64) + cp;
      kk[i] = rp[G_K / 2]; qq[i] = do_out ? rp[G_Q / 2] : 0u;
    }
#pragma unroll
    for (int i = 0; i < 8; ++i) {
      const int tau = 8 * vg + i;
      const int tok = chunk * 64 + (dir ? (63 - tau) : tau);
      vv[i] = ((const unsigned*)(Hh + (rowbase + tok) * NPAD + G_V + head * 128))[vp2];
    }
  };
  auto stage1 = [&]() __attribute__((always_inline)) {
    float r0 = 0.f, r1 = 0.f;
#pragma unroll
    for (int i = 0; i < 4; ++i) { r0 += lo16(pg[i]); r1 += hi16(pg[i]); g0[i] = r0; g1[i] = r1; }
    *(float2*)(sTot + tg * 64 + ch0) = make_float2(r0, r1);
  };
  gloadA(seg * SLEN); gloadB(seg * SLEN);
  stage1();
  if (SLEN > 1) gloadA(seg * SLEN + 1);
  for (int ci = 0; ci < SLEN; ++ci) {
    const int cidx = seg * SLEN + ci;
    const int chunk = dir ? (63 - cidx) : cidx;
    lds_barrier();
    float off0 = 0.f, off1 = 0.f, ref0 = 0.f, ref1 = 0.f, be0 = 0.f, be1 = 0.f;
#pragma unroll
    for (int j = 0; j < 16; ++j) {
      const float2 t = *(const float2*)(sTot + j * 64 + ch0);
      if (j < tg) { off0 += t.x; off1 += t.y; }
      if (j < 8) { ref0 += t.x; ref1 += t.y; }
      be0 += t.x; be1 += t.y;
    }
    dlog0 += be0; dlog1 += be1;
    const float eref0 = ex2(ref0), eref1 = ex2(ref1), ebr0 = ex2(be0 - ref0), ebr1 = ex2(be1 - ref1);
    const float d0 = off0 - ref0, d1 = off1 - ref1;
    float kh0[4], kh1[4];
#pragma unroll
    for (int i = 0; i < 4; ++i) {
      const int tau = 4 * tg + i;
      const float E0 = ex2(g0[i] + d0), E1 = ex2(g1[i] + d1);
      const float kt0 = lo16(kk[i]) * frcp(E0), kt1 = hi16(kk[i]) * frcp(E1);
      if (do_out) {
        const float qt0 = lo16(qq[i]) * E0, qt1 = hi16(qq[i]) * E1;
        sQt[tau * KPW + cp] = pk2(qt0, qt1);
        sKt[tau * KPW + cp] = pk2(kt0, kt1);
        sQc[tau * KPW + cp] = pk2(qt0 * eref0, qt1 * eref1);
      }
      kh0[i] = kt0 * ebr0; kh1[i] = kt1 * ebr1;
    }
    *(uint2*)(sKhT + ch0 * 72 + 4 * tg) = make_uint2(pk2(kh0[0], kh0[1]), pk2(kh0[2], kh0[3]));
    *(uint2*)(sKhT + (ch0 + 1) * 72 + 4 * tg) = make_uint2(pk2(kh1[0], kh1[1]), pk2(kh1[2], kh1[3]));
    *(u32x4*)(sVT + (2 * vp2) * 72 + 8 * vg) = PACK8_LO(vv);
    *(u32x4*)(sVT + (2 * vp2 + 1) * 72 + 8 * vg) = PACK8_HI(vv);
    if (tg == 0) *(float2*)(sD + ch0) = make_float2(ex2(be0), ex2(be1));
    if (do_out) scan_write_state<K, V>(smem, S, w, lane);
    if (ci + 1 < SLEN) gloadB(cidx + 1);
    lds_barrier();
    scan_core<K, V, false>(smem, S, OB + (rowbase + (size_t)chunk * 64) * 512 + head * 128, dir, w, lane, do_out, nullptr);
    if (ci + 1 < SLEN) { stage1(); if (ci + 2 < SLEN) gloadA(cidx + 2); }
  }
  if (!do_out) {
    state_store<K, V>(sbuf, S, w, lane);
    if (tg == 0) *(float2*)((float*)(p.ws + OFF_DB) + ((size_t)it * NSEG + seg) * 128 + ch0) = make_float2(ex2(dlog0), ex2(dlog1));
  }
  lds_barrier();
}

DEV void ssd_item(const ParamsG& p, int l, int it, int seg, int mode, unsigned char* smem) {
  const int j32 = it - 32, bl = j32 >> 4, head = (j32 >> 1) & 7, dir = j32 & 1;
  const bool do_out = (mode == 3);
  constexpr int K = 128, V = 64, KPW = 68;
  const int tid = launder(threadIdx.x), lane = tid & 63, w = tid >> 6;
  const int cp = tid & 63, tg = tid >> 6, n0 = 2 * cp;
  const int xp = tid & 31, xg = tid >> 5;
  const int grp = head >> 2;
  const bf16_t* U = (const bf16_t*)(p.ws + OFF_U);
  const float* SMALL = (const float*)(p.ws + OFF_SMALL);
  bf16_t* OB = (bf16_t*)(p.ws + OFF_OBUF) + (size_t)(1 * 2 + dir) * TH * 512;
  const size_t rowbase = (size_t)bl * SEQ;
  unsigned* sQt = (unsigned*)(smem + L_QT); unsigned* sKt = (unsigned*)(smem + L_KT); unsigned* sQc = (unsigned*)(smem + L_QC);
  bf16_t* sKhT = (bf16_t*)(smem + L_KHT); bf16_t* sVT = (bf16_t*)(smem + L_VT);
  float* sD = (float*)(smem + L_D);
  const float dtb = p.dt_bias[(l * 2 + dir) * 8 + head];
  const float Acoef = -__expf(p.a_log[(l * 2 + dir) * 8 + head]) * LOG2E;
  f32x16 S[1]; S[0] = zero16();
  bf16_t* sbuf = (bf16_t*)(p.ws + OFF_SB2) + ((size_t)j32 * NSEG + seg) * 8192;
  if (do_out) state_combine<K, V>((const bf16_t*)(p.ws + OFF_SB2) + (size_t)j32 * NSEG * 8192, 8192, (const float*)(p.ws + OFF_DB) + (size_t)it * NSEG * 128, seg, S, w, lane);
  float dlog = 0.f;
  unsigned bb[8], cc[8], xx[4];
  float rdt = 0.f;
  auto gloadA = [&](int cidx) __attribute__((always_inline)) {
    const int chunk = dir ? (63 - cidx) : cidx;
    if (w == 0) {
      const int tok = chunk * 64 + (dir ? (63 - lane) : lane);
      rdt = SMALL[(rowbase + tok) * 48 + dir * 8 + head];
    }
  };
  auto gloadB = [&](int cidx) __attribute__((always_inline)) {
    const int chunk = dir ? (63 - cidx) : cidx;
#pragma unroll
    for (int i = 0; i < 8; ++i) {
      const int tau = 8 * tg + i;
      const int tok = chunk * 64 + (dir ? (63 - tau) : tau);
      const unsigned* rp = (const unsigned*)(U + (rowbase + tok) * 1024 + grp * 128) + cp;
      bb[i] = rp[512 / 2]; cc[i] = do_out ? rp[768 / 2] : 0u;
    }
#pragma unroll
    for (int i = 0; i < 4; ++i) {
      const int tau = 4 * xg + i;
      const int tok = chunk * 64 + (dir ? (63 - tau) : tau);
      xx[i] = ((const unsigned*)(U + (rowbase + tok) * 1024 + head * 64))[xp];
    }
  };
  auto stage1 = [&](int par) __attribute__((always_inline)) {
    if (w == 0) {
      const float xv = rdt + dtb;
      const float dt = (xv > 20.f) ? xv : log1pf(__expf(xv));
      float a = dt * Acoef;
#pragma unroll
      for (int o = 1; o < 64; o <<= 1) { const float t = __shfl_up(a, o); if (lane >= o) a += t; }
      ((float*)(smem + L_ACS))[par * 64 + lane] = a; ((float*)(smem + L_DT))[par * 64 + lane] = dt;
    }
  };
  gloadA(seg * SLEN); gloadB(seg * SLEN);
  stage1(0);
  if (SLEN > 1) gloadA(seg * SLEN + 1);
  for (int ci = 0; ci < SLEN; ++ci) {
    const int cidx = seg * SLEN + ci;
    const int chunk = dir ? (63 - cidx) : cidx;
    const float* sAcs = (const float*)(smem + L_ACS) + (ci & 1) * 64;
    const float* sDt = (const float*)(smem + L_DT) + (ci & 1) * 64;
    lds_barrier();
    const float aend = sAcs[63];
    dlog += aend;
    {
      float kh0[8], kh1[8];
#pragma unroll
      for (int i = 0; i < 8; ++i) {
        const int tau = 8 * tg + i;
        const float ac = sAcs[tau];
        const float eb = ex2(aend - ac);
        kh0[i] = lo16(bb[i]) * eb; kh1[i] = hi16(bb[i]) * eb;
        if (do_out) {
          const float ea = ex2(ac);
          sKt[tau * KPW + cp] = bb[i];
          sQt[tau * KPW + cp] = cc[i];
          sQc[tau * KPW + cp] = pk2(lo16(cc[i]) * ea, hi16(cc[i]) * ea);
        }
      }
      *(u32x4*)(sKhT + n0 * 72 + 8 * tg) = CVT8(kh0);
      *(u32x4*)(sKhT + (n0 + 1) * 72 + 8 * tg) = CVT8(kh1);
      float x0[4], x1[4];
#pragma unroll
      for (int i = 0; i < 4; ++i) { const float dtv = sDt[4 * xg + i]; x0[i] = lo16(xx[i]) * dtv; x1[i] = hi16(xx[i]) * dtv; }
      *(uint2*)(sVT + (2 * xp) * 72 + 4 * xg) = make_uint2(pk2(x0[0], x0[1]), pk2(x0[2], x0[3]));
      *(uint2*)(sVT + (2 * xp + 1) * 72 + 4 * xg) = make_uint2(pk2(x1[0], x1[1]), pk2(x1[2], x1[3]));
      if (tg == 0) *(float2*)(sD + n0) = make_float2(ex2(aend), ex2(aend));
    }
    if (do_out) scan_write_state<K, V>(smem, S, w, lane);
    if (ci + 1 < SLEN) gloadB(cidx + 1);
    lds_barrier();
    scan_core<K, V, true>(smem, S, OB + (rowbase + (size_t)chunk * 64) * 512 + head * 64, dir, w, lane, do_out, sAcs);
    if (ci + 1 < SLEN) { stage1((ci + 1) & 1); if (ci + 2 < SLEN) gloadA(cidx + 2); }
  }
  if (!do_out) {
    state_store<K, V>(sbuf, S, w, lane);
    if (tg == 0) *(float2*)((float*)(p.ws + OFF_DB) + ((size_t)it * NSEG + seg) * 128 + n0) = make_float2(ex2(dlog), ex2(dlog));
  }
  lds_barrier();
}

DEV void phase_prep(const ParamsG& p, int l, int hf, int rep, unsigned char* smem) {
  const int tid = launder(threadIdx.x), lane = tid & 63;
  bf16_t* Hh = (bf16_t*)(p.ws + OFF_H);
  bf16_t* U = (bf16_t*)(p.ws + OFF_U);
  bf16_t* Gb = (bf16_t*)(p.ws + OFF_G);
  bf16_t* VT = (bf16_t*)(p.ws + OFF_VT);
  const float* SMALLp = (const float*)(p.ws + OFF_SMALL);
  float2* stab = (float2*)smem;
  float* slow = (float*)(smem + 8192);
  bf16_t* sT = (bf16_t*)(smem + 12288);
  {
    const float2* tabg = (const float2*)(p.ws + OFF_TAB);
    for (int i = tid; i < 1024; i += NT) stab[i] = tabg[i];
  }
  const int cg8 = (tid & 127) * 8, rsub = tid >> 7;
  const float* cw = (const float*)(p.conv_w + (size_t)l * 5 * 1024); const float* cb = (const float*)(p.conv_b + (size_t)l * 1024);
  float wv[5][8], bv[8];
#pragma unroll
  for (int j = 0; j < 5; ++j)
#pragma unroll
    for (int e = 0; e < 8; ++e) wv[j][e] = cw[j * 1024 + cg8 + e];
#pragma unroll
  for (int e = 0; e < 8; ++e) bv[e] = cb[cg8 + e];
  const int gd = tid >> 8, gc = tid & 255;
  const int i16 = lane & 15;
  const float* gq = (const float*)(p.q_gain + l * 64 + 4 * i16); const float* gk = (const float*)(p.k_gain + l * 64 + 4 * i16);
  const float gqv[4] = {gq[0], gq[1], gq[2], gq[3]}, gkv[4] = {gk[0], gk[1], gk[2], gk[3]};
  for (int grp = blockIdx.x; grp < TH / 32; grp += gridDim.x) {
    const int r0 = grp * 32;
    lds_barrier();
    const u32x4 vt = *(const u32x4*)(Hh + (size_t)(r0 + (tid >> 4)) * NPAD + A_V + (tid & 15) * 8);
    const float2 lowv = *(const float2*)(SMALLp + (size_t)(r0 + (tid >> 4)) * 48 + 16 + (tid & 15) * 2);
    *(u32x4*)(sT + (tid >> 4) * 136 + (tid & 15) * 8) = vt;
    *(float2*)(slow + (tid >> 4) * 32 + (tid & 15) * 2) = lowv;
#pragma unroll 1
    for (int ps = 0; ps < 2; ++ps) {
      const int ra = r0 + 16 * ps + 4 * rsub, ta = ra & (SEQ - 1);
      u32x4 xc[8];
#pragma unroll
      for (int m = 0; m < 8; ++m) {
        const int sq = ta + m - 2;
        xc[m] = (u32x4){0u, 0u, 0u, 0u};
        if (sq >= 0 && sq < SEQ) xc[m] = *(const u32x4*)(Hh + (size_t)(ra + m - 2) * NPAD + S_X + cg8);
      }
#pragma unroll
      for (int o4 = 0; o4 < 4; ++o4) {
        float u[8];
#pragma unroll
        for (int e = 0; e < 8; ++e) u[e] = bv[e];
#pragma unroll
        for (int j = 0; j < 5; ++j)
#pragma unroll
          for (int e = 0; e < 4; ++e) { u[2 * e] += wv[j][2 * e] * lo16(xc[o4 + j][e]); u[2 * e + 1] += wv[j][2 * e + 1] * hi16(xc[o4 + j][e]); }
        u32x4 o;
#pragma unroll
        for (int e = 0; e < 4; ++e) {
          const float a = u[2 * e] * frcp(1.f + ex2(fminf(-u[2 * e] * LOG2E, 80.f)));
          const float b = u[2 * e + 1] * frcp(1.f + ex2(fminf(-u[2 * e + 1] * LOG2E, 80.f)));
          o[e] = pk2(a, b);
        }
        *(u32x4*)(U + (size_t)(ra + o4) * 1024 + cg8) = o;
      }
    }
    lds_barrier();
    if (rep == 0) {
#pragma unroll 1
      for (int ub = 0; ub < 10; ub += 5) {
        uint2 xq[5];
#pragma unroll
        for (int u = 0; u < 5; ++u) {
          const int pi = (ub + u) * 32 + (tid >> 4), row = r0 + pi / 10, hd = pi % 10;
          xq[u] = *(const uint2*)(Hh + (size_t)row * NPAD + ((hd < 8) ? (A_Q + hd * 64) : (A_K + (hd - 8) * 64)) + 4 * i16);
        }
#pragma unroll
        for (int u = 0; u < 5; ++u) {
          const int pi = (ub + u) * 32 + (tid >> 4), row = r0 + pi / 10, hd = pi % 10;
          const bool isq = hd < 8;
          const float x[4] = {lo16(xq[u].x), hi16(xq[u].x), lo16(xq[u].y), hi16(xq[u].y)};
          float ss = x[0] * x[0] + x[1] * x[1] + x[2] * x[2] + x[3] * x[3];
          ss += __shfl_xor(ss, 1); ss += __shfl_xor(ss, 2); ss += __shfl_xor(ss, 4); ss += __shfl_xor(ss, 8);
          const float rstd = rsqrtf(ss * (1.f / 64.f) + 1e-6f);
          const int t = row & (SEQ - 1);
          const int pos = (i16 < 8) ? (t >> 6) : (t & 63);
          const float osc = isq ? QSCALE : 1.f;
          float o[4];
#pragma unroll
          for (int e = 0; e < 4; ++e) {
            const float v = x[e] * rstd * (isq ? gqv[e] : gkv[e]);
            const float pv = __shfl_xor(v, 4);
            const float2 cs = stab[pos * 16 + 4 * (i16 & 3) + e];
            o[e] = ((i16 & 4) ? (v * cs.x + pv * cs.y) : (v * cs.x - pv * cs.y)) * osc;
          }
          *(uint2*)(Hh + (size_t)row * NPAD + (isq ? (A_Q + hd * 64) : (A_K + (hd - 8) * 64)) + 4 * i16) = make_uint2(pk2(o[0], o[1]), pk2(o[2], o[3]));
        }
      }
    }
    float w2c[16];
#pragma unroll
    for (int r = 0; r < 16; ++r) w2c[r] = p.gk_w2[((size_t)(l * 2 + gd) * 16 + r) * 256 + gc];
    const float gbias = p.gk_b[(l * 2 + gd) * 256 + gc];
#pragma unroll 4
    for (int rr = 0; rr < 32; ++rr) {
      const float4* lp4 = (const float4*)(slow + rr * 32 + gd * 16);
      float gkk = gbias;
#pragma unroll
      for (int r4 = 0; r4 < 4; ++r4) { const float4 lw = lp4[r4]; gkk += lw.x * w2c[4 * r4] + lw.y * w2c[4 * r4 + 1] + lw.z * w2c[4 * r4 + 2] + lw.w * w2c[4 * r4 + 3]; }
      const float l2 = (fminf(gkk, 0.f) * LOG2E - lg2(1.f + ex2(-fabsf(gkk) * LOG2E))) * (1.f / 16.f);
      Gb[(size_t)(r0 + rr) * 512 + tid] = f2bf(l2);
    }
    {
      const int c = tid >> 2, tq = (tid & 3) * 8;
      unsigned v[8];
#pragma unroll
      for (int i = 0; i < 8; ++i) v[i] = sT[(tq + i) * 136 + c];
      const int bl = r0 >> 12, t0 = (r0 & (SEQ - 1)) + tq;
      *(u32x4*)(VT + ((size_t)((bl * 2 + (c >> 6)) * 64 + (c & 63))) * SEQ + t0) = (u32x4){v[0] | (v[1] << 16), v[2] | (v[3] << 16), v[4] | (v[5] << 16), v[6] | (v[7] << 16)};
    }
  }
  lds_barrier();
}

DEV void phase_mix(const ParamsG& p, int l, int hf, int slot, int mode, int att_lo, int att_hi, int vid_lo, int vid_hi, unsigned char* smem) {
  unsigned* ctr = (unsigned*)(p.ws + OFF_CTRL) + CTR_WORD0 + slot * 16;
  volatile int* sItem = (volatile int*)(smem + LDS_BYTES - 16);
  const int n_scan = 64 * NSEG;
  int hi = n_scan + (att_hi - att_lo); if (vid_hi < hi) hi = vid_hi;
  for (;;) {
    lds_barrier();
    if (threadIdx.x == 0) *sItem = vid_lo + (int)atomicAdd(ctr, 1u);
    lds_barrier();
    const int vid = *sItem;
    if (vid >= hi) break;
    if (vid < n_scan) {
      int seg = vid >> 6, it = vid & 63;
      {
        if (vid < 16 * NSEG) { it = vid & 15; seg = vid >> 4; }
        else if (vid < 48 * NSEG) { const int v2 = vid - 16 * NSEG; it = 32 + (v2 & 31); seg = v2 >> 5; }
        else { const int v2 = vid - 48 * NSEG; it = 16 + (v2 & 15); seg = v2 >> 4; }
      }
      if (mode == 1 && seg == NSEG - 1) continue;
#if PROBE_REP > 0
      if (slot >= 40 && PROBE_TYPE >= 0 && ((it < 16) ? 0 : (it < 32) ? 1 : 2) != PROBE_TYPE) continue;
#endif
      if (it < 16) { if (PH_MASK & 0x100) hgrn_item(p, l, it, seg, mode, smem); }
      else if (it < 32) { if (PH_MASK & 0x200) gla_item(p, l, it, seg, mode, smem); }
      else { if (PH_MASK & 0x400) ssd_item(p, l, it, seg, mode, smem); }
    } else { if (PH_MASK & 0x800) attn_item(p, l, att_lo + (vid - n_scan), smem); }
  }
}

DEV void phase_scan2(const ParamsG& p) {
  const size_t gtid = (size_t)blockIdx.x * NT + threadIdx.x, gsz = (size_t)gridDim.x * NT;
  const float* DB = (const float*)(p.ws + OFF_DB);
  for (size_t e = gtid; e < 655360; e += gsz) {
    float* buf; const float* dp; int stride;
    if (e < 262144) { const int it = (int)(e >> 14), idx = (int)(e & 16383); buf = (float*)(p.ws + OFF_SB0) + (size_t)it * NSEG * 16384 + idx; stride = 16384; dp = DB + (size_t)it * NSEG * 128 + (idx >> 7); }
    else if (e < 393216) { const int e2 = (int)(e - 262144), j = e2 >> 13, idx = e2 & 8191; buf = (float*)(p.ws + OFF_SB1) + (size_t)j * NSEG * 8192 + idx; stride = 8192; dp = DB + (size_t)(16 + j) * NSEG * 128 + (idx >> 7); }
    else { const int e3 = (int)(e - 393216), j = e3 >> 13, idx = e3 & 8191; buf = (float*)(p.ws + OFF_SB2) + (size_t)j * NSEG * 8192 + idx; stride = 8192; dp = DB + (size_t)(32 + j) * NSEG * 128 + (idx >> 6); }
    float u[NSEG - 1], d[NSEG - 1];
#pragma unroll
    for (int sg = 0; sg < NSEG - 1; ++sg) { u[sg] = buf[(size_t)sg * stride]; d[sg] = dp[sg * 128]; }
    float st = 0.f;
#pragma unroll
    for (int sg = 0; sg < NSEG; ++sg) { buf[(size_t)sg * stride] = st; if (sg < NSEG - 1) st = d[sg] * st + u[sg]; }
  }
}

DEV float bfe(const u32x4& v, int j) { return (j & 1) ? hi16(v[j >> 1]) : lo16(v[j >> 1]); }
DEV void phase_fin(const ParamsG& p, int l, int hf) {
  const int tid = launder(threadIdx.x), lane = tid & 63, w = tid >> 6;
  const bf16_t* Hh = (const bf16_t*)(p.ws + OFF_H);
  const bf16_t* OB = (const bf16_t*)(p.ws + OFF_OBUF);
  bf16_t* MX = (bf16_t*)(p.ws + OFF_MIXED);
  const int c0 = lane * 8;
  const float* cw = (const float*)(p.conv_w + (size_t)l * 5 * 1024); const float* cb = (const float*)(p.conv_b + (size_t)l * 1024);
  for (int r0 = (blockIdx.x * 8 + w) * 4; r0 < TH; r0 += gridDim.x * 32) {
    {
      u32x4 at[4], a[4], b[4], z[4];
#pragma unroll
      for (int i = 0; i < 4; ++i) {
        const bf16_t* hrow = Hh + (size_t)(r0 + i) * NPAD;
        at[i] = *(const u32x4*)(hrow + A_Q + c0);
        a[i] = *(const u32x4*)(OB + ((size_t)0 * TH + r0 + i) * 512 + c0); b[i] = *(const u32x4*)(OB + ((size_t)1 * TH + r0 + i) * 512 + c0);
        z[i] = *(const u32x4*)(hrow + H_Z + c0);
      }
      float gn[8];
#pragma unroll
      for (int j = 0; j < 8; ++j) gn[j] = p.hgrn_norm[l * 512 + c0 + j];
#pragma unroll
      for (int i = 0; i < 4; ++i) {
        *(u32x4*)(MX + (size_t)(r0 + i) * DI + c0) = at[i];
        float o[8]; float ss = 0.f;
#pragma unroll
        for (int j = 0; j < 8; ++j) { o[j] = bfe(a[i], j) + bfe(b[i], j); ss += o[j] * o[j]; }
#pragma unroll
        for (int of = 32; of >= 1; of >>= 1) ss += __shfl_xor(ss, of);
        const float rstd = rsqrtf(ss * (1.f / 512.f) + 1e-6f);
        float y[8];
#pragma unroll
        for (int j = 0; j < 8; ++j) { const float zz = bfe(z[i], j); y[j] = o[j] * rstd * gn[j] * (zz * frcp(1.f + ex2(fminf(-zz * LOG2E, 80.f)))); }
        *(u32x4*)(MX + (size_t)(r0 + i) * DI + 512 + c0) = (u32x4){pk2(y[0], y[1]), pk2(y[2], y[3]), pk2(y[4], y[5]), pk2(y[6], y[7])};
      }
    }
    {
      u32x4 a[4], b[4], z[4];
#pragma unroll
      for (int i = 0; i < 4; ++i) {
        a[i] = *(const u32x4*)(OB + ((size_t)4 * TH + r0 + i) * 512 + c0); b[i] = *(const u32x4*)(OB + ((size_t)5 * TH + r0 + i) * 512 + c0);
        z[i] = *(const u32x4*)(Hh + (size_t)(r0 + i) * NPAD + G_Z + c0);
      }
      float gn[8];
#pragma unroll
      for (int j = 0; j < 8; ++j) gn[j] = p.gla_norm[l * 128 + ((c0 + j) & 127)];
#pragma unroll
      for (int i = 0; i < 4; ++i) {
        float o[8]; float ss = 0.f;
#pragma unroll
        for (int j = 0; j < 8; ++j) { o[j] = bfe(a[i], j) + bfe(b[i], j); ss += o[j] * o[j]; }
#pragma unroll
        for (int of = 8; of >= 1; of >>= 1) ss += __shfl_xor(ss, of);
        const float rstd = rsqrtf(ss * (1.f / 128.f) + 1e-6f);
        float y[8];
#pragma unroll
        for (int j = 0; j < 8; ++j) { const float zz = bfe(z[i], j); y[j] = o[j] * rstd * gn[j] * (zz * frcp(1.f + ex2(fminf(-zz * LOG2E, 80.f)))); }
        *(u32x4*)(MX + (size_t)(r0 + i) * DI + 1536 + c0) = (u32x4){pk2(y[0], y[1]), pk2(y[2], y[3]), pk2(y[4], y[5]), pk2(y[6], y[7])};
      }
    }
    {
      u32x4 a[4], b[4], z[4], xr[8];
      const int t0 = r0 & (SEQ - 1);
#pragma unroll
      for (int i = 0; i < 4; ++i) {
        a[i] = *(const u32x4*)(OB + ((size_t)2 * TH + r0 + i) * 512 + c0); b[i] = *(const u32x4*)(OB + ((size_t)3 * TH + r0 + i) * 512 + c0);
        z[i] = *(const u32x4*)(Hh + (size_t)(r0 + i) * NPAD + S_Z + c0);
      }
#pragma unroll
      for (int m = 0; m < 8; ++m) {
        const int sq = t0 + m - 2;
        xr[m] = (u32x4){0u, 0u, 0u, 0u};
        if (sq >= 0 && sq < SEQ) xr[m] = *(const u32x4*)(Hh + (size_t)(r0 + m - 2) * NPAD + S_X + c0);
      }
      float gn[8], cbv[8];
#pragma unroll
      for (int j = 0; j < 8; ++j) { gn[j] = p.ssd_norm[l * 512 + c0 + j]; cbv[j] = cb[c0 + j]; }
      const float dsk = p.ssd_d[l * 8 + (c0 >> 6)];
#pragma unroll
      for (int i = 0; i < 4; ++i) {
        float u[8];
#pragma unroll
        for (int j = 0; j < 8; ++j) u[j] = cbv[j];
#pragma unroll
        for (int jj = 0; jj < 5; ++jj)
#pragma unroll
          for (int j = 0; j < 8; ++j) u[j] += cw[jj * 1024 + c0 + j] * bfe(xr[i + jj], j);
        float y[8]; float ss = 0.f;
#pragma unroll
        for (int j = 0; j < 8; ++j) {
          const float zz = bfe(z[i], j);
          const float xs = u[j] * frcp(1.f + ex2(fminf(-u[j] * LOG2E, 80.f)));
          y[j] = (bfe(a[i], j) + bfe(b[i], j) + dsk * xs) * (zz * frcp(1.f + ex2(fminf(-zz * LOG2E, 80.f))));
          ss += y[j] * y[j];
        }
#pragma unroll
        for (int of = 32; of >= 1; of >>= 1) ss += __shfl_xor(ss, of);
        const float rstd = rsqrtf(ss * (1.f / 512.f) + 1e-6f);
#pragma unroll
        for (int j = 0; j < 8; ++j) y[j] = y[j] * rstd * gn[j];
        *(u32x4*)(MX + (size_t)(r0 + i) * DI + 1024 + c0) = (u32x4){pk2(y[0], y[1]), pk2(y[2], y[3]), pk2(y[4], y[5]), pk2(y[6], y[7])};
      }
    }
  }
}

#define XB_TMO      128
#define XB_XCNT(j)  (256  + 64 * (j))
#define XB_XSUB(j)  (1280 + 64 * (j))
#define XB_XGEN(j)  (2304 + 64 * (j))
#define XB_TOP      3328
#define XB_TOPGEN   3392
#define XB_SPIN_CAP (1u << 22)
#define LAS __attribute__((address_space(3)))
DEV unsigned xb_ld(unsigned* p) { return __hip_atomic_load(p, __ATOMIC_RELAXED, __HIP_MEMORY_SCOPE_AGENT); }
DEV unsigned xb_add(unsigned* p, unsigned v) { return __hip_atomic_fetch_add(p, v, __ATOMIC_RELAXED, __HIP_MEMORY_SCOPE_AGENT); }
DEV unsigned xb_xcc_id() { return (unsigned)__builtin_amdgcn_s_getreg((3 << 11) | 20) & 0xFu; }
#define XB_SPIN(cond, bar) do { unsigned _sp = 0; while (cond) { __builtin_amdgcn_s_sleep(1); \
    if ((++_sp & 255u) == 0u) { if (xb_ld(&(bar)[XB_TMO])) break; if (_sp > XB_SPIN_CAP) { atomicAdd(&(bar)[XB_TMO], 1u); break; } } } } while (0)
struct XcdBarrier { unsigned* bar; unsigned x; volatile LAS unsigned* st; };
DEV XcdBarrier xcd_barrier_post(unsigned* bar, volatile LAS unsigned* st) {
  XcdBarrier b; b.bar = bar; b.x = xb_xcc_id(); b.st = st;
  if (threadIdx.x == 0) (void)xb_add(&bar[XB_XCNT(b.x)], 1u);
  return b;
}
DEV void xcd_barrier_complete(unsigned* bar, unsigned x, unsigned& nloc, unsigned& nx) {
  const unsigned G = gridDim.x * gridDim.y * gridDim.z;
  unsigned sum, cnt, mine, sp = 0u;
  for (;;) {
    sum = 0u; cnt = 0u; mine = 0u;
#pragma unroll
    for (unsigned j = 0; j < 16; ++j) { const unsigned c = xb_ld(&bar[XB_XCNT(j)]); sum += c; cnt += (c > 0u) ? 1u : 0u; mine = (j == x) ? c : mine; }
    if (sum == G) break;
    __builtin_amdgcn_s_sleep(1);
    if ((++sp & 255u) == 0u) { if (xb_ld(&bar[XB_TMO])) break; if (sp > XB_SPIN_CAP) { atomicAdd(&bar[XB_TMO], 1u); break; } }
  }
  nloc = mine > 0u ? mine : 1u; nx = cnt > 0u ? cnt : 1u;
}
DEV void xcd_barrier(const XcdBarrier& b) {
  asm volatile("s_waitcnt vmcnt(0)" ::: "memory");
  __syncthreads();
  if (threadIdx.x == 0) {
    unsigned* bar = b.bar;
    __builtin_amdgcn_s_waitcnt(0);
    unsigned nloc = b.st[0], nx = b.st[1];
    if (nloc == 0u) { xcd_barrier_complete(bar, b.x, nloc, nx); b.st[0] = nloc; b.st[1] = nx; }
    const unsigned old = xb_add(&bar[XB_XSUB(b.x)], 1u);
    const unsigned gen = old / nloc;
    if (old + 1u == (gen + 1u) * nloc) {
      __builtin_amdgcn_fence(__ATOMIC_RELEASE, "agent");
      asm volatile("s_waitcnt vmcnt(0)" ::: "memory");
      const unsigned og = xb_add(&bar[XB_TOP], 1u);
      const unsigned tg = og / nx;
      if (og + 1u == (tg + 1u) * nx) xb_add(&bar[XB_TOPGEN], 1u);
      else XB_SPIN(xb_ld(&bar[XB_TOPGEN]) == tg, bar);
      __builtin_amdgcn_fence(__ATOMIC_ACQUIRE, "agent");
      xb_add(&bar[XB_XGEN(b.x)], 1u);
      asm volatile("s_waitcnt vmcnt(0)" ::: "memory");
    } else {
      XB_SPIN(xb_ld(&bar[XB_XGEN(b.x)]) == gen, bar);
      __builtin_amdgcn_fence(__ATOMIC_ACQUIRE, "agent");
      asm volatile("s_waitcnt vmcnt(0)" ::: "memory");
    }
  }
  __syncthreads();
}

DEV void run_phase(const ParamsG& p, int ph, int rep, unsigned char* smem) {
  if (ph == 0) { if (PH_MASK & 1) { phase_pro(p, smem); convert_weights(p, 0, 3, smem); } return; }
  if (ph == 21) { if (PH_MASK & 16) phase_outproj(p, 1, 1, smem); return; }
  if (ph == 22) { if (PH_MASK & 32) phase_ln(p, 1, 1); return; }
  const int q = ph - 1, blk = q / 5, st = q % 5, l = blk >> 1, hf = blk & 1;
  if (st == 0) {
    if (blk > 0 && (PH_MASK & 16)) phase_outproj(p, (blk - 1) >> 1, (blk - 1) & 1, smem);
    if (PH_MASK & 2) phase_inproj(p, l, hf, blk > 0 ? 16 : 0, smem);
  } else if (st == 1) {
    if (blk > 0 && rep == 0 && (PH_MASK & 32)) phase_ln(p, (blk - 1) >> 1, (blk - 1) & 1);
    if (PH_MASK & 4) phase_prep(p, l, hf, rep, smem);
    if ((PH_MASK & 1) && rep == 0 && blk == 1) convert_weights(p, 1, 1, smem);
    if ((PH_MASK & 1) && rep == 0 && blk == 2) convert_weights(p, 1, 2, smem);
  }
  else if (st == 2) { if (PH_MASK & 0xF00) phase_mix(p, l, hf, ph + 40 * rep, 1, 0, ATT_SPLIT, rep ? PROBE_LO : 0, rep ? PROBE_HI : 100000, smem); }
  else if (st == 3) { if (PH_MASK & 0xF00) phase_mix(p, l, hf, ph + 40 * rep, 3, ATT_SPLIT, 256, rep ? PROBE_LO : 0, rep ? PROBE_HI : 100000, smem); }
  else { if (PH_MASK & 8) phase_fin(p, l, hf); }
}
__global__ void __launch_bounds__(NT) mega(Params p) {
  extern __shared__ __attribute__((aligned(16))) unsigned char smem[];
#if ONE_LAUNCH
  volatile LAS unsigned* xst = (volatile LAS unsigned*)(smem + LDS_BYTES - 32);
  if (threadIdx.x == 0) { xst[0] = 0u; xst[1] = 0u; }
  __syncthreads();
  XcdBarrier xb = xcd_barrier_post((unsigned*)(p.ws + OFF_CTRL), xst);
#endif
  ParamsG* lp = (ParamsG*)(smem + 147456);
  if (threadIdx.x == 0) {
    lp->x = (GAS const float*)p.x; lp->w_in = (GAS const float*)p.w_in; lp->q_gain = (GAS const float*)p.q_gain; lp->k_gain = (GAS const float*)p.k_gain;
    lp->lb_logits = (GAS const float*)p.lb_logits; lp->hgrn_norm = (GAS const float*)p.hgrn_norm; lp->conv_w = (GAS const float*)p.conv_w; lp->conv_b = (GAS const float*)p.conv_b;
    lp->dt_bias = (GAS const float*)p.dt_bias; lp->a_log = (GAS const float*)p.a_log; lp->ssd_d = (GAS const float*)p.ssd_d; lp->ssd_norm = (GAS const float*)p.ssd_norm;
    lp->gk_w2 = (GAS const float*)p.gk_w2; lp->gk_b = (GAS const float*)p.gk_b; lp->gla_norm = (GAS const float*)p.gla_norm; lp->w_out = (GAS const float*)p.w_out;
    lp->ln_g = (GAS const float*)p.ln_g; lp->ln_b = (GAS const float*)p.ln_b; lp->out = (GAS float*)p.out; lp->ws = (GAS unsigned char*)p.ws;
  }
  __syncthreads();
  const int ph_begin = p.phase_begin, ph_end = p.phase_end;
  for (int ph = ph_begin; ph < ph_end; ++ph) {
    int nrep = 0;
#if PROBE_REP > 0
    {
      const int q = ph - 1, st = q % 5;
      const bool idem = (ph >= 1 && ph <= 20) && (st == PROBE_ST) && (st >= 1 || ph <= PROBE_PHMAX) && (ph >= PROBE_PHMIN);
      if (idem) nrep = PROBE_REP;
    }
#endif
    for (int r = 0; r <= nrep; ++r) {
      run_phase(*lp, ph, r, smem);
#if ONE_LAUNCH
      if (r < nrep || ph + 1 < ph_end) xcd_barrier(xb);
#endif
    }
  }
}

extern "C" void kernel_launch(void* const* d_in, const int* in_sizes, int n_in, void* d_out, int out_size, void* d_ws, size_t ws_size,
                              hipStream_t stream) {
  static int grid_blocks = 0;
  if (!grid_blocks) {
    int dev = 0, cus = 0, per_cu = 0;
    hipGetDevice(&dev);
    hipDeviceGetAttribute(&cus, hipDeviceAttributeMultiprocessorCount, dev);
    hipFuncSetAttribute((const void*)mega, hipFuncAttributeMaxDynamicSharedMemorySize, LDS_BYTES);
    hipOccupancyMaxActiveBlocksPerMultiprocessor(&per_cu, mega, NT, LDS_BYTES);
    if (per_cu < 1) per_cu = 1;
    grid_blocks = cus;
  }
  Params p{};
  p.x = (const float*)d_in[0]; p.w_in = (const float*)d_in[1]; p.q_gain = (const float*)d_in[2]; p.k_gain = (const float*)d_in[3];
  p.lb_logits = (const float*)d_in[4]; p.hgrn_norm = (const float*)d_in[5]; p.conv_w = (const float*)d_in[6]; p.conv_b = (const float*)d_in[7];
  p.dt_bias = (const float*)d_in[8]; p.a_log = (const float*)d_in[9]; p.ssd_d = (const float*)d_in[10]; p.ssd_norm = (const float*)d_in[11];
  p.gk_w2 = (const float*)d_in[12]; p.gk_b = (const float*)d_in[13]; p.gla_norm = (const float*)d_in[14]; p.w_out = (const float*)d_in[15];
  p.ln_g = (const float*)d_in[16]; p.ln_b = (const float*)d_in[17];
  p.out = (float*)d_out; p.ws = (unsigned char*)d_ws;
  hipMemsetAsync(d_ws, 0, CTRL_BYTES, stream);
#if ONE_LAUNCH
  p.phase_begin = 0; p.phase_end = NPHASE;
  void* args[] = {&p};
  (void)args;
  hipLaunchKernelGGL(mega, dim3(grid_blocks), dim3(NT), LDS_BYTES, stream, p);
#else
  for (int ph = 0; ph < NPHASE; ++ph) {
    p.phase_begin = ph; p.phase_end = ph + 1;
    hipLaunchKernelGGL(mega, dim3(grid_blocks), dim3(NT), LDS_BYTES, stream, p);
  }
#endif
}
```

Before: 1.877 ms.

## Split GEMM tails into half tiles, batch LDS loads before MFMAs, add SSD pass1

Several changes are bundled. The in- and out-projection GEMMs now process leftover or all tiles as 128-row half tiles, so the last wave is better balanced across CUs. Several MFMA loops (mma32, the attention QK/PV steps, the state updates) now load all operands from LDS first and place a sched_barrier before the MFMAs, to hide LDS latency. The change also adds a specialized SSD pass-1 item and a new work order for mode 1, assigns the first work item from blockIdx instead of an atomic, and switches streaming reads in the postprocess and LN phases to nontemporal loads. Together these raise register pressure and add code-size risk, and the half tiles reuse the B operand less.

Measured after the change: 1.759 ms. 1.07x faster.

```diff
diff --git a/kernel.hip b/kernel.hip
--- a/kernel.hip
+++ b/kernel.hip
@@ -108,11 +108,14 @@
   const int r = lane & 31, h = lane >> 5;
   const bf16_t* ap = a + r * lda + 8 * h;
   const bf16_t* bp = b + r * ldb + 8 * h;
-#pragma unroll 4
-  for (int k = 0; k < KD; k += 16) {
-    bf16x8 av = *(const bf16x8*)(ap + k);
-    bf16x8 bv = *(const bf16x8*)(bp + k);
-    acc = __builtin_amdgcn_mfma_f32_32x32x16_bf16(av, bv, acc, 0, 0, 0);
+#pragma unroll 1
+  for (int k0 = 0; k0 < KD; k0 += 64) {
+    bf16x8 av[4], bv[4];
+#pragma unroll
+    for (int j = 0; j < 4; ++j) { av[j] = *(const bf16x8*)(ap + k0 + 16 * j); bv[j] = *(const bf16x8*)(bp + k0 + 16 * j); }
+    __builtin_amdgcn_sched_barrier(0);
+#pragma unroll
+    for (int j = 0; j < 4; ++j) acc = __builtin_amdgcn_mfma_f32_32x32x16_bf16(av[j], bv[j], acc, 0, 0, 0);
   }
 }
 
@@ -234,55 +237,64 @@
     __device__ bool next(int i, Unit& u) const {
         const int total = rpx * nN, full = (total / ncu) * ncu;
         int j = c + i * ncu;
+        if (skew < 0 && j >= full) return false;
         if (skew > 0 && j >= full) { const int cc = c - skew; j = (cc >= 0 && i == total / ncu) ? full + cc : total; }
         if (j >= total) return false; u.pm = rpx * x + (j % rpx); u.pn = j / rpx; return true; }
+    __device__ bool tail(int q, Unit& u, int& hh) const {
+        const int total = rpx * nN, full = (total / ncu) * ncu, left = total - full;
+        if (q >= 2 * left) return false;
+        const int j = full + (q % left); hh = q / left; u.pm = rpx * x + (j % rpx); u.pn = j / rpx; return true; }
     __device__ __forceinline__ void a_ready(const Unit&) const {}
     __device__ __forceinline__ void done(const Unit&) const {}
 };
 struct EpiIn {
     static constexpr bool PERM = true, AFTER_DRAIN = false;
     bf16_t* O; int ldc; float* small; int small_pn;
-    __device__ __forceinline__ void operator()(const f32x4 (&acc)[2][2][4][2], const Unit& u, int wr, int wc, int fr, int fq) const {
-        const int row0 = u.pm * BM + wr * 64 + fr, col0 = u.pn * BM + wc * 32 + 8 * fq;
-        if (u.pn == small_pn) {
+    __device__ __forceinline__ void one(const f32x4 (&a)[2][4][2], int pn, int row0, int wc, int fq) const {
+        const int col0 = pn * BM + wc * 32 + 8 * fq;
+        if (pn == small_pn) {
             const int c = wc * 32 + 8 * fq;
             if (c < 48) {
 #pragma unroll
-                for (int ai = 0; ai < 2; ++ai)
-#pragma unroll
-                    for (int m = 0; m < 4; ++m) { float* rp = small + (size_t)(row0 + ai * HALF + m * 16) * 48 + c; *(f32x4*)rp = acc[ai][0][m][0]; *(f32x4*)(rp + 4) = acc[ai][0][m][1]; }
+                for (int m = 0; m < 4; ++m) { float* rp = small + (size_t)(row0 + m * 16) * 48 + c; *(f32x4*)rp = a[0][m][0]; *(f32x4*)(rp + 4) = a[0][m][1]; }
             }
             return;
         }
-        const int act = (u.pn == 5 || u.pn == 6) ? 1 : ((u.pn == 21) ? 2 : 0);
-#pragma unroll
-        for (int ai = 0; ai < 2; ++ai)
-#pragma unroll
-            for (int m = 0; m < 4; ++m) { bf16_t* rowp = O + (size_t)(row0 + ai * HALF + m * 16) * ldc + col0;
-#pragma unroll
-                for (int bj = 0; bj < 2; ++bj) { f32x4 v0 = acc[ai][bj][m][0], v1 = acc[ai][bj][m][1];
-                    if (act == 1) {
-#pragma unroll
-                        for (int e = 0; e < 4; ++e) {
-                            v0[e] = v0[e] * __builtin_amdgcn_rcpf(1.f + __builtin_amdgcn_exp2f(fminf(-v0[e] * 1.4426950408889634f, 80.f))) * 0.08838834764831845f;
-                            v1[e] = v1[e] * __builtin_amdgcn_rcpf(1.f + __builtin_amdgcn_exp2f(fminf(-v1[e] * 1.4426950408889634f, 80.f))) * 0.08838834764831845f; }
-                    } else if (act == 2) { v0 = v0 * 0.125f; v1 = v1 * 0.125f; }
-                    u32x4 w; w.x = cvt_pk_bf16(v0[0], v0[1]); w.y = cvt_pk_bf16(v0[2], v0[3]); w.z = cvt_pk_bf16(v1[0], v1[1]); w.w = cvt_pk_bf16(v1[2], v1[3]);
-                    *(u32x4*)(rowp + bj * HALF) = w; } }
+        const int act = (pn == 5 || pn == 6) ? 1 : ((pn == 21) ? 2 : 0);
+#pragma unroll
+        for (int m = 0; m < 4; ++m) { bf16_t* rowp = O + (size_t)(row0 + m * 16) * ldc + col0;
+#pragma unroll
+            for (int bj = 0; bj < 2; ++bj) { f32x4 v0 = a[bj][m][0], v1 = a[bj][m][1];
+                if (act == 1) {
+#pragma unroll
+                    for (int e = 0; e < 4; ++e) {
+                        v0[e] = v0[e] * __builtin_amdgcn_rcpf(1.f + __builtin_amdgcn_exp2f(fminf(-v0[e] * 1.4426950408889634f, 80.f))) * 0.08838834764831845f;
+                        v1[e] = v1[e] * __builtin_amdgcn_rcpf(1.f + __builtin_amdgcn_exp2f(fminf(-v1[e] * 1.4426950408889634f, 80.f))) * 0.08838834764831845f; }
+                } else if (act == 2) { v0 = v0 * 0.125f; v1 = v1 * 0.125f; }
+                u32x4 w; w.x = cvt_pk_bf16(v0[0], v0[1]); w.y = cvt_pk_bf16(v0[2], v0[3]); w.z = cvt_pk_bf16(v1[0], v1[1]); w.w = cvt_pk_bf16(v1[2], v1[3]);
+                *(u32x4*)(rowp + bj * HALF) = w; } }
+    }
+    __device__ __forceinline__ void operator()(const f32x4 (&acc)[2][2][4][2], const Unit& u, int wr, int wc, int fr, int fq) const {
+        const int row0 = u.pm * BM + wr * 64 + fr;
+#pragma unroll
+        for (int ai = 0; ai < 2; ++ai) one(acc[ai], u.pn, row0 + ai * HALF, wc, fq);
     }
 };
 struct EpiOut {
     static constexpr bool PERM = true, AFTER_DRAIN = false;
     const float* X; float* Y; int ldc; float alpha;
+    __device__ __forceinline__ void one(const f32x4 (&a)[2][4][2], int pn, int row0, int wc, int fq) const {
+        const int col0 = pn * BM + wc * 32 + 8 * fq;
+#pragma unroll
+        for (int m = 0; m < 4; ++m) { const size_t off = (size_t)(row0 + m * 16) * ldc + col0;
+#pragma unroll
+            for (int bj = 0; bj < 2; ++bj) { const f32x4 x0 = *(const f32x4*)(X + off + bj * HALF), x1 = *(const f32x4*)(X + off + bj * HALF + 4);
+                *(f32x4*)(Y + off + bj * HALF) = x0 * alpha + a[bj][m][0]; *(f32x4*)(Y + off + bj * HALF + 4) = x1 * alpha + a[bj][m][1]; } }
+    }
     __device__ __forceinline__ void operator()(const f32x4 (&acc)[2][2][4][2], const Unit& u, int wr, int wc, int fr, int fq) const {
-        const int row0 = u.pm * BM + wr * 64 + fr, col0 = u.pn * BM + wc * 32 + 8 * fq;
-#pragma unroll
-        for (int ai = 0; ai < 2; ++ai)
-#pragma unroll
-            for (int m = 0; m < 4; ++m) { const size_t off = (size_t)(row0 + ai * HALF + m * 16) * ldc + col0;
-#pragma unroll
-                for (int bj = 0; bj < 2; ++bj) { const f32x4 x0 = *(const f32x4*)(X + off + bj * HALF), x1 = *(const f32x4*)(X + off + bj * HALF + 4);
-                    *(f32x4*)(Y + off + bj * HALF) = x0 * alpha + acc[ai][bj][m][0]; *(f32x4*)(Y + off + bj * HALF + 4) = x1 * alpha + acc[ai][bj][m][1]; } }
+        const int row0 = u.pm * BM + wr * 64 + fr;
+#pragma unroll
+        for (int ai = 0; ai < 2; ++ai) one(acc[ai], u.pn, row0 + ai * HALF, wc, fq);
     }
 };
 
@@ -404,21 +416,85 @@
 #undef PG8_BAR
 #undef PG8_SCHED
 }
+
+template <class Epi>
+__device__ __forceinline__ void gemm_half(PG8_LAS unsigned char* lds, const Gemm g, int pm, int pn, int hh, const Epi& E) {
+    const int tid = launder((int)threadIdx.x), wid = __builtin_amdgcn_readfirstlane(tid >> 6), lane = tid & 63, wr = wid >> 2, wc = wid & 3, fr = lane & 15, fq = lane >> 4;
+    const int K = g.K, nt = K / BK;
+    unsigned voffA[2], voffB[2];
+#pragma unroll
+    for (int i = 0; i < 2; ++i) { int R, C; stage_rc(tid * 16 + i * 8192, R, C); const int Rb = Epi::PERM ? ((R & ~31) + perm32(R & 31)) : R;
+        voffA[i] = (unsigned)(R * K + C) * 2u; voffB[i] = (unsigned)(Rb * K + C) * 2u; }
+    const size_t kstep = (size_t)(BK * 2);
+    const size_t hstep = (size_t)HALF * K * 2;
+    const unsigned ldsw = (unsigned)wid * 1024u;
+    const int aoff = lds_byte(wr * 64 + fr, fq * 8), boff = lds_byte(wc * 32 + fr, fq * 8);
+    constexpr int SETB = 3 * HTB;
+#define HU_STAGE(bufoff, gbase, voff) do { _Pragma("unroll") for (int _i = 0; _i < 2; ++_i) \
+        __builtin_amdgcn_global_load_lds((const unsigned*)((const char*)(gbase) + (voff)[_i]), (PG8_LAS unsigned*)(lds + (bufoff) + ldsw + _i * 8192), 16, 0, 0); } while (0)
+#define HU_STAGE3(so, kt) do { HU_STAGE((so), cB + (size_t)(kt) * kstep, voffB); HU_STAGE((so) + HTB, cB + hstep + (size_t)(kt) * kstep, voffB); HU_STAGE((so) + 2 * HTB, cA + (size_t)(kt) * kstep, voffA); } while (0)
+#define HU_LDA(dst, so) do { _Pragma("unroll") for (int m = 0; m < 4; ++m) _Pragma("unroll") for (int k = 0; k < 2; ++k) dst[m][k] = *(const PG8_LAS bf16x8*)(lds + (so) + 2 * HTB + aoff + m * 2048 + k * 1024); } while (0)
+#define HU_LDB(dst, so, h) do { _Pragma("unroll") for (int n = 0; n < 2; ++n) _Pragma("unroll") for (int k = 0; k < 2; ++k) dst[n][k] = *(const PG8_LAS bf16x8*)(lds + (so) + (h) * HTB + boff + n * 2048 + k * 1024); } while (0)
+#define HU_MMA(bj, At, Bt) do { __builtin_amdgcn_s_setprio(1); _Pragma("unroll") for (int m = 0; m < 4; ++m) _Pragma("unroll") for (int n = 0; n < 2; ++n) _Pragma("unroll") for (int k = 0; k < 2; ++k) \
+        acc[bj][m][n] = __builtin_amdgcn_mfma_f32_16x16x32_bf16(Bt[n][k], At[m][k], acc[bj][m][n], 0, 0, 0); __builtin_amdgcn_s_setprio(0); } while (0)
+#define HU_WAIT_V(n) asm volatile("s_waitcnt vmcnt(" #n ")" ::: "memory")
+#define HU_WAIT_L(n) asm volatile("s_waitcnt lgkmcnt(" #n ")" ::: "memory")
+#define HU_BAR __builtin_amdgcn_s_barrier()
+#define HU_SCHED __builtin_amdgcn_sched_barrier(0)
+    f32x4 acc[2][4][2];
+#pragma unroll
+    for (int b = 0; b < 2; ++b)
+#pragma unroll
+        for (int m = 0; m < 4; ++m)
+#pragma unroll
+            for (int n = 0; n < 2; ++n) acc[b][m][n] = (f32x4){0.f, 0.f, 0.f, 0.f};
+    bf16x8 At[4][2], B0[2][2], B1[2][2];
+    const char* cA = (const char*)g.A + ((size_t)pm * 2 + hh) * hstep; const char* cB = (const char*)g.Bt + (size_t)pn * 2 * hstep;
+    HU_STAGE3(0, 0);
+    if (wr == 1) HU_BAR;
+    HU_WAIT_V(0); HU_BAR;
+    HU_STAGE3(SETB, 1);
+    HU_BAR;
+    int so = 0, so2 = 2 * SETB;
+    for (int t = 0; t < nt; ++t) {
+        HU_LDB(B0, so, 0); HU_LDB(B1, so, 1); HU_SCHED; HU_LDA(At, so);
+        if (t + 2 < nt) { HU_STAGE3(so2, t + 2); HU_WAIT_V(6); } else { HU_WAIT_V(0); }
+        HU_WAIT_L(0); HU_BAR; HU_MMA(0, At, B0); HU_MMA(1, At, B1); HU_BAR; HU_SCHED;
+        so = (so == 2 * SETB) ? 0 : so + SETB; so2 = (so2 == 2 * SETB) ? 0 : so2 + SETB;
+    }
+    if (wr == 0) HU_BAR;
+    E.one(acc, pn, pm * BM + hh * HALF + wr * 64 + fr, wc, fq);
+    HU_BAR;
+#undef HU_STAGE
+#undef HU_STAGE3
+#undef HU_LDA
+#undef HU_LDB
+#undef HU_MMA
+#undef HU_WAIT_V
+#undef HU_WAIT_L
+#undef HU_BAR
+#undef HU_SCHED
+}
 }
 
 DEV void phase_inproj(const ParamsG& p, int l, int hf, int skew, unsigned char* smem) {
   pg8::Gemm g{(const bf16_t*)(p.ws + OFF_XB) + (size_t)hf * TH * DM, (const bf16_t*)(p.ws + OFF_WIN), TH, NPAD, DM};
-  pg8::XcdOrder S; S.init(TH, NPAD, skew);
+  pg8::XcdOrder S; S.init(TH, NPAD, -1);
   pg8::EpiIn E{(bf16_t*)(p.ws + OFF_H), NPAD, (float*)(p.ws + OFF_SMALL), SM0 / 256};
   pg8::gemm_phase<pg8::EpiIn, pg8::XcdOrder, true, true>((PG8_LAS unsigned char*)smem, g, S, E);
+  for (int q = S.c; ; q += S.ncu) { pg8::Unit u; int hh; if (!S.tail(q, u, hh)) break; pg8::gemm_half<pg8::EpiIn>((PG8_LAS unsigned char*)smem, g, u.pm, u.pn, hh, E); }
 }
 
 DEV void phase_outproj(const ParamsG& p, int l, int hf, unsigned char* smem) {
   pg8::Gemm g{(const bf16_t*)(p.ws + OFF_MIXED), (const bf16_t*)(p.ws + OFF_WOUT), TH, DM, DI};
-  pg8::XcdOrder S; S.init(TH, DM);
+  pg8::XcdOrder S; S.init(TH, DM, -1);
   const float* xin = (const float*)(((l == 0) ? p.x : (GAS const float*)p.out) + (size_t)hf * TH * DM);
   pg8::EpiOut E{xin, (float*)(p.out + (size_t)hf * TH * DM), DM, DN_ALPHA};
-  pg8::gemm_phase<pg8::EpiOut, pg8::XcdOrder, true, true>((PG8_LAS unsigned char*)smem, g, S, E);
+  const int total = S.rpx * S.nN;
+  for (int q = S.c; q < 2 * total; q += S.ncu) {
+    const int j = q % total, hh = q / total;
+    pg8::gemm_half<pg8::EpiOut>((PG8_LAS unsigned char*)smem, g, S.rpx * S.x + (j % S.rpx), j / S.rpx, hh, E);
+  }
 }
 
 DEV void phase_ln(const ParamsG& p, int l, int hf) {
@@ -430,7 +506,7 @@
 #pragma unroll
     for (int i = 0; i < 4; ++i)
 #pragma unroll
-      for (int j = 0; j < 4; ++j) v[i][j] = ((const f32x4*)(p.out + (size_t)(hf * TH + r0 + i) * DM))[j * 64 + lane];
+      for (int j = 0; j < 4; ++j) v[i][j] = __builtin_nontemporal_load((const f32x4*)(p.out + (size_t)(hf * TH + r0 + i) * DM) + j * 64 + lane);
     f32x4 gg[4], bb[4];
 #pragma unroll
     for (int j = 0; j < 4; ++j) { gg[j] = ((const f32x4*)g)[j * 64 + lane]; bb[j] = ((const f32x4*)b)[j * 64 + lane]; }
@@ -485,12 +561,14 @@
     const bf16_t* sK = (const bf16_t*)(smem + st * 18432);
 #pragma unroll
     for (int i = 0; i < 16; ++i) { s0[i] = -M2; s1[i] = -M2; }
+    bf16x8 a0[4], a1[4];
+#pragma unroll
+    for (int ks = 0; ks < 4; ++ks) { a0[ks] = *(const bf16x8*)(sK + r * 72 + ks * 16 + 8 * h); a1[ks] = *(const bf16x8*)(sK + (32 + r) * 72 + ks * 16 + 8 * h); }
+    __builtin_amdgcn_sched_barrier(0);
 #pragma unroll
     for (int ks = 0; ks < 4; ++ks) {
-      const bf16x8 a0 = *(const bf16x8*)(sK + r * 72 + ks * 16 + 8 * h);
-      const bf16x8 a1 = *(const bf16x8*)(sK + (32 + r) * 72 + ks * 16 + 8 * h);
-      s0 = __builtin_amdgcn_mfma_f32_32x32x16_bf16(a0, qf[ks], s0, 0, 0, 0);
-      s1 = __builtin_amdgcn_mfma_f32_32x32x16_bf16(a1, qf[ks], s1, 0, 0, 0);
+      s0 = __builtin_amdgcn_mfma_f32_32x32x16_bf16(a0[ks], qf[ks], s0, 0, 0, 0);
+      s1 = __builtin_amdgcn_mfma_f32_32x32x16_bf16(a1[ks], qf[ks], s1, 0, 0, 0);
     }
   };
   auto soft = [&](f32x16& s0, f32x16& s1, PB (&pb)[2][2]) __attribute__((always_inline)) {
@@ -506,16 +584,23 @@
   };
   auto pv = [&](int st, const PB (&pb)[2][2]) __attribute__((always_inline)) {
     const bf16_t* sV = (const bf16_t*)(smem + st * 18432 + 9216);
+    union VF { bf16x8 v; uint2 u[2]; };
+    VF a0[2][2], a1[2][2];
 #pragma unroll
     for (int kt2 = 0; kt2 < 2; ++kt2)
 #pragma unroll
       for (int s = 0; s < 2; ++s) {
         const int kb = kt2 * 32 + 16 * s + 4 * h;
-        union { bf16x8 v; uint2 u[2]; } a0, a1;
-        a0.u[0] = *(const uint2*)(sV + r * 72 + kb); a0.u[1] = *(const uint2*)(sV + r * 72 + kb + 8);
-        a1.u[0] = *(const uint2*)(sV + (32 + r) * 72 + kb); a1.u[1] = *(const uint2*)(sV + (32 + r) * 72 + kb + 8);
-        o0 = __builtin_amdgcn_mfma_f32_32x32x16_bf16(a0.v, pb[kt2][s].v, o0, 0, 0, 0);
-        o1 = __builtin_amdgcn_mfma_f32_32x32x16_bf16(a1.v, pb[kt2][s].v, o1, 0, 0, 0);
+        a0[kt2][s].u[0] = *(const uint2*)(sV + r * 72 + kb); a0[kt2][s].u[1] = *(const uint2*)(sV + r * 72 + kb + 8);
+        a1[kt2][s].u[0] = *(const uint2*)(sV + (32 + r) * 72 + kb); a1[kt2][s].u[1] = *(const uint2*)(sV + (32 + r) * 72 + kb + 8);
+      }
+    __builtin_amdgcn_sched_barrier(0);
+#pragma unroll
+    for (int kt2 = 0; kt2 < 2; ++kt2)
+#pragma unroll
+      for (int s = 0; s < 2; ++s) {
+        o0 = __builtin_amdgcn_mfma_f32_32x32x16_bf16(a0[kt2][s].v, pb[kt2][s].v, o0, 0, 0, 0);
+        o1 = __builtin_amdgcn_mfma_f32_32x32x16_bf16(a1[kt2][s].v, pb[kt2][s].v, o1, 0, 0, 0);
       }
   };
   auto compute2 = [&](int sta, int stb) __attribute__((always_inline)) {
@@ -609,6 +694,15 @@
   if (do_out && w < NOT) {
     const int tt = w / NVT, nt = w % NVT;
     f32x16 acc = zero16();
+    union VB { bf16x8 v; uint2 u[2]; };
+    VB vbf[2][2];
+#pragma unroll
+    for (int st = 0; st < 2; ++st)
+#pragma unroll
+      for (int s2 = 0; s2 < 2; ++s2) {
+        const int kb = st * 32 + 16 * s2 + 4 * h;
+        vbf[st][s2].u[0] = *(const uint2*)(sVT + (nt * 32 + c) * 72 + kb); vbf[st][s2].u[1] = *(const uint2*)(sVT + (nt * 32 + c) * 72 + kb + 8);
+      }
 #pragma unroll
     for (int st = 0; st < 2; ++st) {
       if (st <= tt) {
@@ -628,10 +722,7 @@
           union { bf16x8 v; unsigned u[4]; } pa;
 #pragma unroll
           for (int j = 0; j < 4; ++j) pa.u[j] = pk2(pt[8 * s2 + 2 * j], pt[8 * s2 + 2 * j + 1]);
-          const int kb = st * 32 + 16 * s2 + 4 * h;
-          union { bf16x8 v; uint2 u[2]; } vb;
-          vb.u[0] = *(const uint2*)(sVT + (nt * 32 + c) * 72 + kb); vb.u[1] = *(const uint2*)(sVT + (nt * 32 + c) * 72 + kb + 8);
-          acc = __builtin_amdgcn_mfma_f32_32x32x16_bf16(pa.v, vb.v, acc, 0, 0, 0);
+          acc = __builtin_amdgcn_mfma_f32_32x32x16_bf16(pa.v, vbf[st][s2].v, acc, 0, 0, 0);
         }
       }
     }
@@ -655,12 +746,25 @@
       }
     }
   }
-#pragma unroll
-  for (int i = 0; i < NS; ++i) {
-    const int tile = w * NS + i, kt = tile / NVT, nt = tile % NVT;
-#pragma unroll
-    for (int reg = 0; reg < 16; ++reg) S[i][reg] *= sD[kt * 32 + rowoff(reg, h)];
-    mma32<64>(S[i], sKhT + kt * 32 * 72, 72, sVT + nt * 32 * 72, 72, lane);
+  {
+    const int kt = (w * NS) / NVT;
+    f32x4 dv[4];
+#pragma unroll
+    for (int g = 0; g < 4; ++g) dv[g] = *(const f32x4*)(sD + kt * 32 + 8 * g + 4 * h);
+#pragma unroll
+    for (int i = 0; i < NS; ++i) {
+      const int nt = (w * NS + i) % NVT;
+      const bf16_t* ap = sKhT + kt * 32 * 72 + c * 72 + 8 * h;
+      const bf16_t* bp = sVT + nt * 32 * 72 + c * 72 + 8 * h;
+      bf16x8 av[4], bv[4];
+#pragma unroll
+      for (int j = 0; j < 4; ++j) { av[j] = *(const bf16x8*)(ap + 16 * j); bv[j] = *(const bf16x8*)(bp + 16 * j); }
+      __builtin_amdgcn_sched_barrier(0);
+#pragma unroll
+      for (int reg = 0; reg < 16; ++reg) S[i][reg] *= dv[reg >> 2][reg & 3];
+#pragma unroll
+      for (int j = 0; j < 4; ++j) S[i] = __builtin_amdgcn_mfma_f32_32x32x16_bf16(av[j], bv[j], S[i], 0, 0, 0);
+    }
   }
 }
 
@@ -1027,6 +1131,70 @@
   lds_barrier();
 }
 
+DEV void ssd_pass1_item(const ParamsG& p, int l, int it, int seg, unsigned char* smem) {
+  const int j32 = it - 32, bl = j32 >> 4, head = (j32 >> 1) & 7, dir = j32 & 1;
+  constexpr int K = 128, V = 64;
+  const int tid = launder(threadIdx.x), lane = tid & 63, w = tid >> 6;
+  const int cp = tid & 63, tg = tid >> 6, n0 = 2 * cp;
+  const int xp = tid & 31, xg = tid >> 5;
+  const int grp = head >> 2;
+  const bf16_t* U = (const bf16_t*)(p.ws + OFF_U);
+  const float* SMALL = (const float*)(p.ws + OFF_SMALL);
+  const size_t rowbase = (size_t)bl * SEQ;
+  float* sW = (float*)(smem + L_TOT); float* sWT = (float*)(smem + L_D);
+  unsigned bb[SLEN][8], xx[SLEN][4];
+#pragma unroll
+  for (int ci = 0; ci < SLEN; ++ci) {
+    const int cidx = seg * SLEN + ci, chunk = dir ? (63 - cidx) : cidx;
+#pragma unroll
+    for (int i = 0; i < 8; ++i) {
+      const int tau = 8 * tg + i, tok = chunk * 64 + (dir ? (63 - tau) : tau);
+      bb[ci][i] = ((const unsigned*)(U + (rowbase + tok) * 1024 + grp * 128 + 512))[cp];
+    }
+#pragma unroll
+    for (int i = 0; i < 4; ++i) {
+      const int tau = 4 * xg + i, tok = chunk * 64 + (dir ? (63 - tau) : tau);
+      xx[ci][i] = ((const unsigned*)(U + (rowbase + tok) * 1024 + head * 64))[xp];
+    }
+  }
+  float dlog;
+  {
+    const float dtb = p.dt_bias[(l * 2 + dir) * 8 + head];
+    const float Acoef = -__expf(p.a_log[(l * 2 + dir) * 8 + head]) * LOG2E;
+    const int n = seg * (SLEN * 64) + tid, pos = dir ? (SEQ - 1 - n) : n;
+    const float xv = SMALL[(rowbase + pos) * 48 + dir * 8 + head] + dtb;
+    const float dt = (xv > 20.f) ? xv : log1pf(__expf(xv));
+    float a = dt * Acoef;
+#pragma unroll
+    for (int o = 1; o < 64; o <<= 1) { const float t = __shfl_up(a, o); if (lane >= o) a += t; }
+    if (lane == 63) sWT[w] = a;
+    lds_barrier();
+    float off = 0.f, tot = 0.f;
+#pragma unroll
+    for (int j = 0; j < 8; ++j) { const float t = sWT[j]; if (j < w) off += t; tot += t; }
+    sW[tid] = dt * ex2(tot - (a + off));
+    dlog = tot;
+    lds_barrier();
+  }
+  f32x16 S[1]; S[0] = zero16();
+#pragma unroll
+  for (int ci = 0; ci < SLEN; ++ci) {
+    bf16_t* sBT = (bf16_t*)(smem + (ci & 1) * 27648); bf16_t* sXT = sBT + 128 * 72;
+    *(u32x4*)(sBT + n0 * 72 + 8 * tg) = PACK8_LO(bb[ci]);
+    *(u32x4*)(sBT + (n0 + 1) * 72 + 8 * tg) = PACK8_HI(bb[ci]);
+    float x0[4], x1[4];
+#pragma unroll
+    for (int i = 0; i < 4; ++i) { const float wv = sW[ci * 64 + 4 * xg + i]; x0[i] = lo16(xx[ci][i]) * wv; x1[i] = hi16(xx[ci][i]) * wv; }
+    *(uint2*)(sXT + (2 * xp) * 72 + 4 * xg) = make_uint2(pk2(x0[0], x0[1]), pk2(x0[2], x0[3]));
+    *(uint2*)(sXT + (2 * xp + 1) * 72 + 4 * xg) = make_uint2(pk2(x1[0], x1[1]), pk2(x1[2], x1[3]));
+    lds_barrier();
+    mma32<64>(S[0], sBT + (w >> 1) * 32 * 72, 72, sXT + (w & 1) * 32 * 72, 72, lane);
+  }
+  state_store<K, V>((bf16_t*)(p.ws + OFF_SB2) + ((size_t)j32 * NSEG + seg) * 8192, S, w, lane);
+  if (tg == 0) *(float2*)((float*)(p.ws + OFF_DB) + ((size_t)it * NSEG + seg) * 128 + n0) = make_float2(ex2(dlog), ex2(dlog));
+  lds_barrier();
+}
+
 DEV void phase_prep(const ParamsG& p, int l, int hf, int rep, unsigned char* smem) {
   const int tid = launder(threadIdx.x), lane = tid & 63;
   bf16_t* Hh = (bf16_t*)(p.ws + OFF_H);
@@ -1153,9 +1321,11 @@
   volatile int* sItem = (volatile int*)(smem + LDS_BYTES - 16);
   const int n_scan = 64 * NSEG;
   int hi = n_scan + (att_hi - att_lo); if (vid_hi < hi) hi = vid_hi;
+  bool first = true;
   for (;;) {
     lds_barrier();
-    if (threadIdx.x == 0) *sItem = vid_lo + (int)atomicAdd(ctr, 1u);
+    if (threadIdx.x == 0) *sItem = vid_lo + (first ? (int)blockIdx.x : (int)(gridDim.x + atomicAdd(ctr, 1u)));
+    first = false;
     lds_barrier();
     const int vid = *sItem;
     if (vid >= hi) break;
@@ -1163,6 +1333,10 @@
       int seg = vid >> 6, it = vid & 63;
       {
         if (vid < 16 * NSEG) { it = vid & 15; seg = vid >> 4; }
+        else if (mode == 1) {
+          if (vid < 32 * NSEG) { const int v2 = vid - 16 * NSEG; it = 16 + (v2 & 15); seg = v2 >> 4; }
+          else { const int v2 = vid - 32 * NSEG; it = 32 + (v2 & 31); seg = v2 >> 5; }
+        }
         else if (vid < 48 * NSEG) { const int v2 = vid - 16 * NSEG; it = 32 + (v2 & 31); seg = v2 >> 5; }
         else { const int v2 = vid - 48 * NSEG; it = 16 + (v2 & 15); seg = v2 >> 4; }
       }
@@ -1172,7 +1346,7 @@
 #endif
       if (it < 16) { if (PH_MASK & 0x100) hgrn_item(p, l, it, seg, mode, smem); }
       else if (it < 32) { if (PH_MASK & 0x200) gla_item(p, l, it, seg, mode, smem); }
-      else { if (PH_MASK & 0x400) ssd_item(p, l, it, seg, mode, smem); }
+      else { if (PH_MASK & 0x400) { if (mode == 1) ssd_pass1_item(p, l, it, seg, smem); else ssd_item(p, l, it, seg, mode, smem); } }
     } else { if (PH_MASK & 0x800) attn_item(p, l, att_lo + (vid - n_scan), smem); }
   }
 }
@@ -1208,9 +1382,9 @@
 #pragma unroll
       for (int i = 0; i < 4; ++i) {
         const bf16_t* hrow = Hh + (size_t)(r0 + i) * NPAD;
-        at[i] = *(const u32x4*)(hrow + A_Q + c0);
-        a[i] = *(const u32x4*)(OB + ((size_t)0 * TH + r0 + i) * 512 + c0); b[i] = *(const u32x4*)(OB + ((size_t)1 * TH + r0 + i) * 512 + c0);
-        z[i] = *(const u32x4*)(hrow + H_Z + c0);
+        at[i] = __builtin_nontemporal_load((const u32x4*)(hrow + A_Q + c0));
+        a[i] = __builtin_nontemporal_load((const u32x4*)(OB + ((size_t)0 * TH + r0 + i) * 512 + c0)); b[i] = __builtin_nontemporal_load((const u32x4*)(OB + ((size_t)1 * TH + r0 + i) * 512 + c0));
+        z[i] = __builtin_nontemporal_load((const u32x4*)(hrow + H_Z + c0));
       }
       float gn[8];
 #pragma unroll
@@ -1234,8 +1408,8 @@
       u32x4 a[4], b[4], z[4];
 #pragma unroll
       for (int i = 0; i < 4; ++i) {
-        a[i] = *(const u32x4*)(OB + ((size_t)4 * TH + r0 + i) * 512 + c0); b[i] = *(const u32x4*)(OB + ((size_t)5 * TH + r0 + i) * 512 + c0);
-        z[i] = *(const u32x4*)(Hh + (size_t)(r0 + i) * NPAD + G_Z + c0);
+        a[i] = __builtin_nontemporal_load((const u32x4*)(OB + ((size_t)4 * TH + r0 + i) * 512 + c0)); b[i] = __builtin_nontemporal_load((const u32x4*)(OB + ((size_t)5 * TH + r0 + i) * 512 + c0));
+        z[i] = __builtin_nontemporal_load((const u32x4*)(Hh + (size_t)(r0 + i) * NPAD + G_Z + c0));
       }
       float gn[8];
 #pragma unroll
@@ -1259,14 +1433,14 @@
       const int t0 = r0 & (SEQ - 1);
 #pragma unroll
       for (int i = 0; i < 4; ++i) {
-        a[i] = *(const u32x4*)(OB + ((size_t)2 * TH + r0 + i) * 512 + c0); b[i] = *(const u32x4*)(OB + ((size_t)3 * TH + r0 + i) * 512 + c0);
-        z[i] = *(const u32x4*)(Hh + (size_t)(r0 + i) * NPAD + S_Z + c0);
+        a[i] = __builtin_nontemporal_load((const u32x4*)(OB + ((size_t)2 * TH + r0 + i) * 512 + c0)); b[i] = __builtin_nontemporal_load((const u32x4*)(OB + ((size_t)3 * TH + r0 + i) * 512 + c0));
+        z[i] = __builtin_nontemporal_load((const u32x4*)(Hh + (size_t)(r0 + i) * NPAD + S_Z + c0));
       }
 #pragma unroll
       for (int m = 0; m < 8; ++m) {
         const int sq = t0 + m - 2;
         xr[m] = (u32x4){0u, 0u, 0u, 0u};
-        if (sq >= 0 && sq < SEQ) xr[m] = *(const u32x4*)(Hh + (size_t)(r0 + m - 2) * NPAD + S_X + c0);
+        if (sq >= 0 && sq < SEQ) xr[m] = __builtin_nontemporal_load((const u32x4*)(Hh + (size_t)(r0 + m - 2) * NPAD + S_X + c0));
       }
       float gn[8], cbv[8];
 #pragma unroll
```
